# Optimization experiments

Hardware: AMD Instinct MI355X
Metric: run time of the kernel (lower is better)

Reference implementation:

```python
"""One inference step of a hybrid streaming encoder trunk (DEPTH layers) for two request groups sharing one set of weights.

Per layer (pre-RMSNorm, plain residual adds):
  xn = RMSNorm(x)
  z  = xn @ w_in   (single combined projection; columns split among all mixers and the merge gates)
  branch A: gated linear attention (GLA, 4 heads, dk=DK, dv=DV, low-rank data-dependent decay, per-token causal)
  branch B: short gated convolution  B * conv3(C * h)  (depthwise width-3, causal)
  branch C: cross-attention (4 heads) into 256 memory tokens
  each branch -> own D_MODEL-wide projection, merged by per-channel sigmoid gates from xn, then one output projection
  x = x + w_out(merge);  x = x + SwiGLU(RMSNorm(x))
Final RMSNorm on the trunk output.

Inputs:
  x_prompt (BATCH, SEQ, D_MODEL), x_sample (DEC_BATCH, DEC_SEQ, D_MODEL)
  state_gla   (DEPTH, DEC_BATCH, GLA_HEADS, GLA_DK, GLA_DV)  carried GLA matrix state
  cache_conv  (DEPTH, DEC_BATCH, CONV_K-1, CONV_W)          last 2 conv input rows (C*h)
  cache_mem_k (DEPTH, DEC_BATCH, N_MEM, XA_HEADS, XA_DH)     memory keys
  cache_mem_v (DEPTH, DEC_BATCH, N_MEM, XA_HEADS, XA_DH)     memory values
  mem_prompt  (BATCH, N_MEM, D_MODEL)
Output tuple:
  (y_prompt (BATCH, SEQ, D_MODEL),
   y_sample (DEC_BATCH, DEC_SEQ, D_MODEL),
   state_gla_prompt   (DEPTH, BATCH, GLA_HEADS, GLA_DK, GLA_DV),
   cache_conv_prompt  (DEPTH, BATCH, CONV_K-1, CONV_W),
   cache_mem_k_prompt (DEPTH, BATCH, N_MEM, XA_HEADS, XA_DH),
   cache_mem_v_prompt (DEPTH, BATCH, N_MEM, XA_HEADS, XA_DH),
   state_gla_sample   (DEPTH, DEC_BATCH, GLA_HEADS, GLA_DK, GLA_DV),
   cache_conv_sample  (DEPTH, DEC_BATCH, CONV_K-1, CONV_W))
"""
import jax, jax.numpy as jnp
from jax import lax
import numpy as np

D_MODEL = 4096
BATCH = 2
SEQ = 8192
DEPTH = 1
DEC_BATCH = 32
DEC_SEQ = 64

CHUNK = 64
GLA_BLOCK = CHUNK // 4
GLA_HEADS = 4
GLA_K = D_MODEL // 4
GLA_V = D_MODEL // 2
GLA_DK = GLA_K // GLA_HEADS
GLA_DV = GLA_V // GLA_HEADS
GATE_RANK = 16
GATE_NORM = 16.0
CONV_W = D_MODEL // 4
CONV_K = 3
XA_HEADS = 4
XA_W = D_MODEL // 4
XA_DH = XA_W // XA_HEADS
N_MEM = 256
D_FF = ((8 * D_MODEL + 3 * 256 - 1) // (3 * 256)) * 256
N_BRANCH = 3
IN_COLS = 2 * GLA_K + 2 * GLA_V + GATE_RANK + 3 * CONV_W + XA_W + N_BRANCH * D_MODEL
EPS = 1e-6


def _rmsnorm(x, g):
    xf = x.astype(jnp.float32)
    y = xf * lax.rsqrt(jnp.mean(xf * xf, axis=-1, keepdims=True) + EPS)
    return (y * g.astype(jnp.float32)).astype(x.dtype)


def _gla(q, k, v, log_a, s0):
    """Exact GLA recurrence S_t = diag(a_t) S_{t-1} + k_t v_t^T, o_t = q_t^T S_t, in blocks of GLA_BLOCK.
    q,k,log_a: (B,T,H,DK); v: (B,T,H,DV); s0: (B,H,DK,DV). Returns o (B,T,H,DV), S_T (float32)."""
    B, T, H, _ = q.shape
    DV = v.shape[-1]
    pad = (-T) % GLA_BLOCK
    nb = (T + pad) // GLA_BLOCK

    def blk(a):
        a = jnp.pad(a.astype(jnp.float32), ((0, 0), (0, pad), (0, 0), (0, 0)))
        return jnp.moveaxis(a.reshape(B, nb, GLA_BLOCK, H, a.shape[-1]), 1, 0)

    qb, kb, vb, gb = blk(q), blk(k), blk(v), blk(log_a)
    b = jnp.cumsum(gb, axis=2)
    b_last = b[:, :, -1]
    q_in = qb * jnp.exp(b)
    k_in = kb * jnp.exp(-b)
    k_out = kb * jnp.exp(b_last[:, :, None] - b)
    mask = jnp.tril(jnp.ones((GLA_BLOCK, GLA_BLOCK), dtype=bool))
    scores = jnp.where(mask, jnp.einsum('nbthk,nbshk->nbhts', q_in, k_in), 0.0)
    o_intra = jnp.einsum('nbhts,nbshv->nbthv', scores, vb)

    def step(S, inp):
        qi, ko, vv, bl = inp
        o = jnp.einsum('bthk,bhkv->bthv', qi, S)
        S = jnp.exp(bl)[..., None] * S + jnp.einsum('bshk,bshv->bhkv', ko, vv)
        return S, o

    S, o_inter = lax.scan(step, s0.astype(jnp.float32), (q_in, k_out, vb, b_last))
    o = jnp.moveaxis(o_intra + o_inter, 0, 1).reshape(B, T + pad, H, DV)[:, :T]
    return o.astype(v.dtype), S


def _mem_kv(mem, g_mem, w_mem_kv):
    B, M, _ = mem.shape
    k, v = jnp.split(_rmsnorm(mem, g_mem) @ w_mem_kv, 2, axis=-1)
    return k.reshape(B, M, XA_HEADS, XA_DH), v.reshape(B, M, XA_HEADS, XA_DH)


def _layer(x, s0, buf, mem_k, mem_v, g_mix, w_in, w_a2, b_a, g_gla_out, w_gla_o, w_conv, w_conv_o,
           w_xa_o, b_merge, w_out, g_ffn, w_ffn_gate, w_ffn_up, w_ffn_down):
    B, T, _ = x.shape
    xn = _rmsnorm(x, g_mix)
    z = xn @ w_in
    sizes = (GLA_K, GLA_K, GLA_V, GATE_RANK, GLA_V, CONV_W, CONV_W, CONV_W, XA_W, D_MODEL, D_MODEL, D_MODEL)
    q, k, v, a_lr, r, cb, cc, ch, xq, m0, m1, m2 = jnp.split(z, list(np.cumsum(sizes)[:-1]), axis=-1)

    q = q.reshape(B, T, GLA_HEADS, GLA_DK) * (GLA_DK ** -0.5)
    k = k.reshape(B, T, GLA_HEADS, GLA_DK)
    v = v.reshape(B, T, GLA_HEADS, GLA_DV)
    log_a = (jax.nn.log_sigmoid((a_lr @ w_a2 + b_a).astype(jnp.float32)) / GATE_NORM).reshape(B, T, GLA_HEADS, GLA_DK)
    o, s_new = _gla(q, k, v, log_a, s0)
    o = _rmsnorm(o, g_gla_out).reshape(B, T, GLA_V) * jax.nn.silu(r)
    y_gla = o @ w_gla_o

    u = cc * ch
    full = jnp.concatenate([buf.astype(u.dtype), u], axis=1)
    conv = sum(full[:, j:j + T] * w_conv[j] for j in range(CONV_K))
    new_buf = full[:, -(CONV_K - 1):]
    y_conv = (cb * conv) @ w_conv_o

    xq = xq.reshape(B, T, XA_HEADS, XA_DH)
    s = jnp.einsum('bthd,bmhd->bhtm', xq, mem_k).astype(jnp.float32) * (XA_DH ** -0.5)
    p = jax.nn.softmax(s, axis=-1).astype(x.dtype)
    y_xa = jnp.einsum('bhtm,bmhd->bthd', p, mem_v).reshape(B, T, XA_W) @ w_xa_o

    mixed = (jax.nn.sigmoid(m0 + b_merge[0]) * y_gla + jax.nn.sigmoid(m1 + b_merge[1]) * y_conv
             + jax.nn.sigmoid(m2 + b_merge[2]) * y_xa)
    x = x + mixed @ w_out

    hn = _rmsnorm(x, g_ffn)
    x = x + (jax.nn.silu(hn @ w_ffn_gate) * (hn @ w_ffn_up)) @ w_ffn_down
    return x, s_new.astype(s0.dtype), new_buf.astype(buf.dtype)


def setup_inputs(seed: int = 0) -> dict:
    key = jax.random.key(seed)
    ks = jax.random.split(key, 32)
    f32 = jnp.float32
    nrm = lambda k, shape, s: jax.random.normal(k, shape, f32) * s
    gain = lambda k, shape: 1.0 + 0.02 * jax.random.normal(k, shape, f32)
    L = DEPTH
    return {
        "x_prompt": nrm(ks[0], (BATCH, SEQ, D_MODEL), 1.0),
        "x_sample": nrm(ks[1], (DEC_BATCH, DEC_SEQ, D_MODEL), 1.0),
        "state_gla": nrm(ks[2], (L, DEC_BATCH, GLA_HEADS, GLA_DK, GLA_DV), 1.0),
        "cache_conv": nrm(ks[3], (L, DEC_BATCH, CONV_K - 1, CONV_W), 1.0),
        "cache_mem_k": nrm(ks[4], (L, DEC_BATCH, N_MEM, XA_HEADS, XA_DH), 1.0),
        "cache_mem_v": nrm(ks[5], (L, DEC_BATCH, N_MEM, XA_HEADS, XA_DH), 1.0),
        "mem_prompt": nrm(ks[6], (BATCH, N_MEM, D_MODEL), 1.0),
        "g_mix": gain(ks[7], (L, D_MODEL)),
        "w_in": nrm(ks[8], (L, D_MODEL, IN_COLS), D_MODEL ** -0.5),
        "w_a2": nrm(ks[9], (L, GATE_RANK, GLA_K), GATE_RANK ** -0.5),
        "b_a": nrm(ks[10], (L, GLA_K), 0.1),
        "g_gla_out": gain(ks[11], (L, GLA_DV)),
        "w_gla_o": nrm(ks[12], (L, GLA_V, D_MODEL), GLA_V ** -0.5),
        "w_conv": nrm(ks[13], (L, CONV_K, CONV_W), CONV_K ** -0.5),
        "w_conv_o": nrm(ks[14], (L, CONV_W, D_MODEL), CONV_W ** -0.5),
        "w_xa_o": nrm(ks[15], (L, XA_W, D_MODEL), XA_W ** -0.5),
        "g_mem": gain(ks[16], (L, D_MODEL)),
        "w_mem_kv": nrm(ks[17], (L, D_MODEL, 2 * XA_W), D_MODEL ** -0.5),
        "b_merge": nrm(ks[18], (L, N_BRANCH, D_MODEL), 0.1),
        "w_out": nrm(ks[19], (L, D_MODEL, D_MODEL), D_MODEL ** -0.5),
        "g_ffn": gain(ks[20], (L, D_MODEL)),
        "w_ffn_gate": nrm(ks[21], (L, D_MODEL, D_FF), D_MODEL ** -0.5),
        "w_ffn_up": nrm(ks[22], (L, D_MODEL, D_FF), D_MODEL ** -0.5),
        "w_ffn_down": nrm(ks[23], (L, D_FF, D_MODEL), D_FF ** -0.5),
        "g_final": gain(ks[24], (D_MODEL,)),
    }


def reference(x_prompt, x_sample, state_gla, cache_conv, cache_mem_k, cache_mem_v, mem_prompt,
              g_mix, w_in, w_a2, b_a, g_gla_out, w_gla_o, w_conv, w_conv_o, w_xa_o, g_mem, w_mem_kv,
              b_merge, w_out, g_ffn, w_ffn_gate, w_ffn_up, w_ffn_down, g_final):
    bp = x_prompt.shape[0]
    hp, hs = x_prompt, x_sample
    gla_p, conv_p, mk_p, mv_p, gla_s, conv_s = [], [], [], [], [], []
    for l in range(DEPTH):
        lw = (g_mix[l], w_in[l], w_a2[l], b_a[l], g_gla_out[l], w_gla_o[l], w_conv[l], w_conv_o[l],
              w_xa_o[l], b_merge[l], w_out[l], g_ffn[l], w_ffn_gate[l], w_ffn_up[l], w_ffn_down[l])
        mk, mv = _mem_kv(mem_prompt, g_mem[l], w_mem_kv[l])
        s0 = jnp.zeros((bp, GLA_HEADS, GLA_DK, GLA_DV), state_gla.dtype)
        buf0 = jnp.zeros((bp, CONV_K - 1, CONV_W), cache_conv.dtype)
        hp, sp, bufp = _layer(hp, s0, buf0, mk, mv, *lw)
        hs, ss, bufs = _layer(hs, state_gla[l], cache_conv[l], cache_mem_k[l], cache_mem_v[l], *lw)
        gla_p.append(sp); conv_p.append(bufp); mk_p.append(mk); mv_p.append(mv)
        gla_s.append(ss); conv_s.append(bufs)
    y_prompt = _rmsnorm(hp, g_final)
    y_sample = _rmsnorm(hs, g_final)
    return (y_prompt, y_sample, jnp.stack(gla_p), jnp.stack(conv_p), jnp.stack(mk_p), jnp.stack(mv_p),
            jnp.stack(gla_s), jnp.stack(conv_s))
```

## Files before the change

kernel.hip:

```cpp
#include <hip/hip_runtime.h>
#include <cstdio>
#include <cstdint>

namespace pg8 {
#define PG8_LAS __attribute__((address_space(3)))
typedef unsigned short bf16_t;
typedef short bf16x8 __attribute__((ext_vector_type(8)));
typedef float f32x4 __attribute__((ext_vector_type(4)));
typedef unsigned u32x4 __attribute__((ext_vector_type(4)));
constexpr int BM = 256, BK = 64, HALF = 128, HTB = HALF * BK * 2  , STAGE_BYTES = 8 * HTB, NXCD = 8, WGM = 8;

__host__ __device__ __forceinline__ int lds_byte(int r, int c) { const int st = (r >> 4) * 2 + (c >> 5), rr = r & 15, cc = c & 31, ob = rr * 64 + cc * 2; return st * 1024 + (ob ^ (((ob >> 9) & 1) << 5)); }
__host__ __device__ __forceinline__ void stage_rc(int b, int& R, int& C) { const int st = b / 1024, sb = b % 1024, swz = sb ^ (((sb >> 9) & 1) << 5); R = (st >> 1) * 16 + swz / 64; C = (st & 1) * 32 + (swz % 64) / 2; }
__host__ __device__ __forceinline__ int perm32(int rho) { const int n = rho >> 4, i = rho & 15; return 8 * (i >> 2) + 4 * n + (i & 3); }

struct Unit { int pm, pn, prob; const char* a; const char* b; };

struct Prob { const char* A; const char* B; int nM, nN; };
struct MultiOrder {
    Prob p[4]; int np, G, c; size_t tstep;
    __host__ __device__ void init(int K, int G_, int c_) { np = 0; G = G_; c = c_; tstep = (size_t)BM * K * 2; }
    __host__ __device__ void add(const void* A, const void* B, int M, int N) { p[np].A = (const char*)A; p[np].B = (const char*)B; p[np].nM = M / BM; p[np].nN = N / BM; ++np; }
    __host__ __device__ bool next(int i, Unit& u) const {
        long L = (long)i * G + c; if (c < 0) return false;
#pragma unroll
        for (int q = 0; q < 4; ++q) { if (q >= np) break;
            const int nM = p[q].nM, nN = p[q].nN, nwg = nM * nN;
            if (L < nwg) {
                int wgid = (int)L; { const int qq = nwg / NXCD, r = nwg % NXCD, xcd = wgid % NXCD, off = wgid / NXCD; wgid = (xcd < r ? xcd * (qq + 1) : r * (qq + 1) + (xcd - r) * qq) + off; }
                const int nig = WGM * nN, gid = wgid / nig, fm = gid * WGM, gsz = (nM - fm) < WGM ? (nM - fm) : WGM;
                u.pm = fm + ((wgid % nig) % gsz); u.pn = (wgid % nig) / gsz; u.prob = q;
                u.a = p[q].A + (size_t)u.pm * tstep; u.b = p[q].B + (size_t)u.pn * tstep; return true; }
            L -= nwg; }
        return false;
    }
    __device__ __forceinline__ void a_ready(const Unit&) const {}
    __device__ __forceinline__ void done(const Unit&) const {}
};
struct StaticOrder : MultiOrder {
    __host__ __device__ void init1(const void* A, const void* B, int M, int N, int K, int G_, int c_) { init(K, G_, c_); add(A, B, M, N); }
};

typedef __bf16 bf16x2_t __attribute__((ext_vector_type(2)));
typedef float f32x2_t __attribute__((ext_vector_type(2)));
__device__ __forceinline__ unsigned cvt_pk_bf16(float lo, float hi) { const f32x2_t f = {lo, hi}; const bf16x2_t b = __builtin_convertvector(f, bf16x2_t); return __builtin_bit_cast(unsigned, b); }

template <class Epi, class Sched, bool ALIGN_EPI = false, bool SP2 = false>
__device__ __forceinline__ void gemm_phase(PG8_LAS unsigned char* lds, const int K, const Sched& S, const Epi& E) {
    int tid_ = threadIdx.x; asm volatile("" : "+v"(tid_)); const int tid = tid_, wid = __builtin_amdgcn_readfirstlane(tid >> 6), lane = tid & 63, wr = wid >> 2, wc = wid & 3, fr = lane & 15, fq = lane >> 4;
    const int nt = K / BK;
    unsigned voffA[2], voffB[2];
#pragma unroll
    for (int i = 0; i < 2; ++i) { int R, C; stage_rc(tid * 16 + i * 8192, R, C); const int Rb = Epi::PERM ? ((R & ~31) + perm32(R & 31)) : R;
        voffA[i] = (unsigned)(R * K + C) * 2u; voffB[i] = (unsigned)(Rb * K + C) * 2u; }
    const size_t kstep = (size_t)(BK * 2);
    const size_t hstep = (size_t)HALF * K * 2;
    const unsigned ldsw = (unsigned)wid * 1024u;
    const int aoff = lds_byte(wr * 64 + fr, fq * 8), boff = lds_byte(wc * 32 + fr, fq * 8);
#define PG8_SA(b, h) (((b) * 2 + (h)) * HTB)
#define PG8_SB(b, h) ((4 + (b) * 2 + (h)) * HTB)
#define PG8_STAGE(bufoff, gbase, voff) do { _Pragma("unroll") for (int _i = 0; _i < 2; ++_i) \
        __builtin_amdgcn_global_load_lds((const unsigned*)((const char*)(gbase) + (voff)[_i]), (PG8_LAS unsigned*)(lds + (bufoff) + ldsw + _i * 8192), 16, 0, 0); } while (0)
#define PG8_LDA(dst, b, h) do { _Pragma("unroll") for (int m = 0; m < 4; ++m) _Pragma("unroll") for (int k = 0; k < 2; ++k) dst[m][k] = *(const PG8_LAS bf16x8*)(lds + PG8_SA(b, h) + aoff + m * 2048 + k * 1024); } while (0)
#define PG8_LDB(dst, b, h) do { _Pragma("unroll") for (int n = 0; n < 2; ++n) _Pragma("unroll") for (int k = 0; k < 2; ++k) dst[n][k] = *(const PG8_LAS bf16x8*)(lds + PG8_SB(b, h) + boff + n * 2048 + k * 1024); } while (0)
#define PG8_MMA(ai, bj, At, Bt) do { __builtin_amdgcn_s_setprio(1); _Pragma("unroll") for (int m = 0; m < 4; ++m) _Pragma("unroll") for (int n = 0; n < 2; ++n) _Pragma("unroll") for (int k = 0; k < 2; ++k) \
        acc[ai][bj][m][n] = __builtin_amdgcn_mfma_f32_16x16x32_bf16(Bt[n][k], At[m][k], acc[ai][bj][m][n], 0, 0, 0); __builtin_amdgcn_s_setprio(0); } while (0)
#define PG8_WAIT_V(n) asm volatile("s_waitcnt vmcnt(" #n ")" ::: "memory")
#define PG8_WAIT_L(n) asm volatile("s_waitcnt lgkmcnt(" #n ")" ::: "memory")
#define PG8_BAR __builtin_amdgcn_s_barrier()
#define PG8_SCHED __builtin_amdgcn_sched_barrier(0)
    Unit cur, nxt; int ui = 0;
    if (!S.next(0, cur)) return;
    f32x4 acc[2][2][4][2];
#pragma unroll
    for (int a = 0; a < 2; ++a)
#pragma unroll
        for (int b = 0; b < 2; ++b)
#pragma unroll
            for (int m = 0; m < 4; ++m)
#pragma unroll
                for (int n = 0; n < 2; ++n) acc[a][b][m][n] = (f32x4){0.f, 0.f, 0.f, 0.f};
    bf16x8 At[4][2], B0[2][2], B1[2][2];
    const char* cA = cur.a; const char* cB = cur.b;
    S.a_ready(cur);
    if constexpr (SP2) {
        PG8_STAGE(PG8_SB(0, 0), cB, voffB); PG8_STAGE(PG8_SB(0, 1), cB + hstep, voffB); PG8_STAGE(PG8_SA(0, 0), cA, voffA); PG8_STAGE(PG8_SA(0, 1), cA + hstep, voffA);
        if (wr == 1) PG8_BAR;
        PG8_WAIT_V(2); PG8_BAR;
        PG8_STAGE(PG8_SB(1, 0), cB + kstep, voffB); PG8_STAGE(PG8_SA(1, 0), cA + kstep, voffA); PG8_STAGE(PG8_SB(1, 1), cB + hstep + kstep, voffB);
        PG8_WAIT_V(6); PG8_BAR;
    } else {
        PG8_STAGE(PG8_SB(0, 0), cB, voffB); PG8_STAGE(PG8_SA(0, 0), cA, voffA); PG8_STAGE(PG8_SB(0, 1), cB + hstep, voffB); PG8_STAGE(PG8_SA(0, 1), cA + hstep, voffA);
        if (wr == 1) PG8_BAR;
        PG8_WAIT_V(4); PG8_BAR;
        PG8_STAGE(PG8_SB(1, 0), cB + kstep, voffB); PG8_STAGE(PG8_SA(1, 0), cA + kstep, voffA); PG8_STAGE(PG8_SB(1, 1), cB + hstep + kstep, voffB);
        PG8_WAIT_V(6); PG8_BAR;
    }
    for (;;) {
        const bool has_next = S.next(ui + 1, nxt);
        const char* nA = has_next ? nxt.a : cA; const char* nB = has_next ? nxt.b : cB;
        for (int t = 0; t < nt; t += 2) {
            const bool last = (t == nt - 2);
            const char* a1 = cA + (size_t)(t + 1) * kstep;
            const char* a2 = last ? nA : cA + (size_t)(t + 2) * kstep; const char* b2 = last ? nB : cB + (size_t)(t + 2) * kstep;
            const char* a3 = a2 + kstep; const char* b3 = b2 + kstep;
            if (last && has_next) S.a_ready(nxt);
            if constexpr (Epi::KHOOK) { if (t == 32 || t == 48) E.khook(acc, cur, t == 32 ? 0 : 1, wr, wc, fr, fq); }
            if constexpr (SP2) {
            PG8_LDB(B0, 0, 0); PG8_LDB(B1, 0, 1); PG8_SCHED; PG8_LDA(At, 0, 0); PG8_STAGE(PG8_SA(1, 1), a1 + hstep, voffA);
            PG8_WAIT_V(8); PG8_WAIT_L(0); PG8_BAR; PG8_MMA(0, 0, At, B0); PG8_MMA(0, 1, At, B1); PG8_BAR; PG8_SCHED;
            PG8_LDA(At, 0, 1); PG8_STAGE(PG8_SB(0, 0), b2, voffB); PG8_STAGE(PG8_SB(0, 1), b2 + hstep, voffB); PG8_STAGE(PG8_SA(0, 0), a2, voffA);
            PG8_WAIT_V(8); PG8_WAIT_L(0); PG8_BAR; PG8_MMA(1, 0, At, B0); PG8_MMA(1, 1, At, B1); PG8_BAR; PG8_SCHED;
            PG8_LDB(B0, 1, 0); PG8_LDB(B1, 1, 1); PG8_SCHED; PG8_LDA(At, 1, 0); PG8_STAGE(PG8_SA(0, 1), a2 + hstep, voffA);
            PG8_WAIT_V(8); PG8_WAIT_L(0); PG8_BAR; PG8_MMA(0, 0, At, B0); PG8_MMA(0, 1, At, B1); PG8_BAR; PG8_SCHED;
            PG8_LDA(At, 1, 1); PG8_STAGE(PG8_SB(1, 0), b3, voffB); PG8_STAGE(PG8_SB(1, 1), b3 + hstep, voffB); PG8_STAGE(PG8_SA(1, 0), a3, voffA);
            PG8_WAIT_V(8); PG8_WAIT_L(0); PG8_BAR; PG8_MMA(1, 0, At, B0); PG8_MMA(1, 1, At, B1); PG8_BAR; PG8_SCHED;
            } else {
            PG8_LDB(B0, 0, 0); PG8_SCHED; PG8_LDA(At, 0, 0); PG8_STAGE(PG8_SA(1, 1), a1 + hstep, voffA);
            PG8_WAIT_L(8); PG8_BAR; PG8_WAIT_L(0); PG8_MMA(0, 0, At, B0); PG8_BAR; PG8_SCHED;
            PG8_LDB(B1, 0, 1); PG8_STAGE(PG8_SB(0, 0), b2, voffB);
            PG8_BAR; PG8_WAIT_L(0); PG8_MMA(0, 1, At, B1); PG8_BAR;
            PG8_LDA(At, 0, 1); PG8_STAGE(PG8_SA(0, 0), a2, voffA);
            PG8_BAR; PG8_WAIT_L(0); PG8_MMA(1, 0, At, B0); PG8_BAR; PG8_SCHED;
            PG8_STAGE(PG8_SB(0, 1), b2 + hstep, voffB);
            PG8_WAIT_V(6); PG8_BAR; PG8_MMA(1, 1, At, B1); PG8_BAR;
            PG8_LDB(B0, 1, 0); PG8_SCHED; PG8_LDA(At, 1, 0); PG8_STAGE(PG8_SA(0, 1), a2 + hstep, voffA);
            PG8_WAIT_L(8); PG8_BAR; PG8_WAIT_L(0); PG8_MMA(0, 0, At, B0); PG8_BAR; PG8_SCHED;
            PG8_LDB(B1, 1, 1); PG8_STAGE(PG8_SB(1, 0), b3, voffB);
            PG8_BAR; PG8_WAIT_L(0); PG8_MMA(0, 1, At, B1); PG8_BAR;
            PG8_LDA(At, 1, 1); PG8_STAGE(PG8_SA(1, 0), a3, voffA);
            PG8_BAR; PG8_WAIT_L(0); PG8_MMA(1, 0, At, B0); PG8_BAR; PG8_SCHED;
            PG8_STAGE(PG8_SB(1, 1), b3 + hstep, voffB);
            PG8_WAIT_V(6); PG8_BAR; PG8_MMA(1, 1, At, B1); PG8_BAR;
            }
        }
        if constexpr (ALIGN_EPI) { if (wr == 0) PG8_BAR; }
        E(acc, cur, wr, wc, fr, fq); S.done(cur);
        if (!has_next) break;
#pragma unroll
        for (int a = 0; a < 2; ++a)
#pragma unroll
            for (int b = 0; b < 2; ++b)
#pragma unroll
                for (int m = 0; m < 4; ++m)
#pragma unroll
                    for (int n = 0; n < 2; ++n) acc[a][b][m][n] = (f32x4){0.f, 0.f, 0.f, 0.f};
        cur = nxt; cA = nA; cB = nB; ++ui;
        if constexpr (ALIGN_EPI) { if (wr == 1) PG8_BAR; }
    }
    PG8_WAIT_V(0);
    if constexpr (!ALIGN_EPI) { if (wr == 0) PG8_BAR; }
    PG8_BAR;
#undef PG8_SA
#undef PG8_SB
#undef PG8_STAGE
#undef PG8_LDA
#undef PG8_LDB
#undef PG8_MMA
#undef PG8_WAIT_V
#undef PG8_WAIT_L
#undef PG8_BAR
#undef PG8_SCHED
}
}

constexpr int NWAVES = 8, NTHR = NWAVES * 64;
constexpr int DM = 4096, TP = 2 * 8192, TS = 32 * 64, T = TP + TS;
constexpr int SEQP = 8192, NCHK = T / 64, NCHK_P = TP / 64;
constexpr int GK = 1024, GV = 2048, DK = 256, DV = 512, NH = 4, RANK = 16;
constexpr int CW = 1024, XW = 1024, XDH = 256, NMEM = 256, DFF = 11008;
constexpr int IN_COLS = 22544;
constexpr int ZS_LD = 10240, G_LD = 12288;
constexpr int ZQ = 0, ZK = 1024, ZV = 2048, ZR = 4096, ZCB = 6144, ZCC = 7168, ZCH = 8192, ZXQ = 9216;
constexpr int NIN_T = 22784;
constexpr int NGU_T = 22016;
constexpr float EPS = 1e-6f;
constexpr size_t O_Y = 0, O_SGP = 75497472, O_CCP = 76546048, O_MKP = 76550144, O_MVP = 77074432, O_SGS = 77598720, O_CCS = 94375936;
constexpr size_t MiB = 1u << 20;
constexpr size_t WS_CTL = 0, CTL_ZERO_BYTES = 1 * MiB;
constexpr size_t WS_RA = 1 * MiB;
constexpr size_t WS_DS0 = WS_RA, WS_DSS = WS_RA + 128 * MiB;
constexpr size_t WS_WBR = 180 * MiB, WS_WOUT = 212 * MiB, WS_WKV = 244 * MiB;
constexpr size_t WS_ZS = 260 * MiB;
constexpr size_t WS_MIX = WS_ZS, WS_HN = WS_ZS + 144 * MiB;
constexpr size_t WS_GATES = 620 * MiB;
constexpr size_t WS_DS1 = 1052 * MiB;
constexpr size_t WS_MKV = 1180 * MiB;
constexpr size_t WS_ALR = 1214 * MiB, WS_MEMN = 1216 * MiB, WS_AOUT = 1220 * MiB, WS_WDN = 1222 * MiB;
constexpr size_t WS_VT = 1308 * MiB;
constexpr size_t WS_KINT = 1380 * MiB;
constexpr size_t WS_MVT = 1416 * MiB;
constexpr size_t WS_END = 1433 * MiB;
constexpr size_t OY_XN = 0, OY_BR = (size_t)T * DM * 2;

constexpr int CW_BAR = 4096;
constexpr int RING_BYTES = 131072, LDSCTL_OFF = RING_BYTES, MISC_OFF = LDSCTL_OFF + 320, LDS_BYTES = 147456;

#define GAS __attribute__((address_space(1)))
#define LAS __attribute__((address_space(3)))
typedef unsigned short bf16;
typedef unsigned v4u __attribute__((ext_vector_type(4)));
typedef unsigned v2u __attribute__((ext_vector_type(2)));
typedef float f32x4 __attribute__((ext_vector_type(4)));
#define LDS_WAIT() asm volatile("s_waitcnt lgkmcnt(0)" ::: "memory")
#define VM_WAIT() asm volatile("s_waitcnt vmcnt(0)" ::: "memory")
__device__ __forceinline__ float bf_lo(unsigned w) { return __uint_as_float(w << 16); }
__device__ __forceinline__ float bf_hi(unsigned w) { return __uint_as_float(w & 0xffff0000u); }
__device__ __forceinline__ float bf1(bf16 b) { return __uint_as_float(((unsigned)b) << 16); }
__device__ __forceinline__ unsigned pk2(float lo, float hi) { return pg8::cvt_pk_bf16(lo, hi); }
__device__ __forceinline__ bf16 f2bf1(float f) { return (bf16)(pg8::cvt_pk_bf16(f, 0.f) & 0xffffu); }
__device__ __forceinline__ void unpack8(const v4u w, float (&f)[8]) { f[0] = bf_lo(w.x); f[1] = bf_hi(w.x); f[2] = bf_lo(w.y); f[3] = bf_hi(w.y); f[4] = bf_lo(w.z); f[5] = bf_hi(w.z); f[6] = bf_lo(w.w); f[7] = bf_hi(w.w); }
__device__ __forceinline__ v4u pack8(const float (&f)[8]) { v4u w; w.x = pk2(f[0], f[1]); w.y = pk2(f[2], f[3]); w.z = pk2(f[4], f[5]); w.w = pk2(f[6], f[7]); return w; }
__device__ __forceinline__ float sigmoidf_(float x) { return __builtin_amdgcn_rcpf(1.f + __expf(-x)); }
__device__ __forceinline__ float wave_sum(float v) {
#pragma unroll
    for (int o = 1; o < 64; o <<= 1) v += __shfl_xor(v, o);
    return v;
}
__device__ __forceinline__ float wave_max(float v) {
#pragma unroll
    for (int o = 1; o < 64; o <<= 1) v = fmaxf(v, __shfl_xor(v, o));
    return v;
}

#define XB_TMO      128
#define XB_XCNT(j)  (256  + 64 * (j))
#define XB_XSUB(j)  (1280 + 64 * (j))
#define XB_XGEN(j)  (2304 + 64 * (j))
#define XB_TOP      3328
#define XB_TOPGEN   3392
#define XCD_BAR_WORDS 3456
#define XB_SPIN_CAP (1u << 22)
__device__ __forceinline__ unsigned xb_ld(unsigned* p)              { return __hip_atomic_load(p, __ATOMIC_RELAXED, __HIP_MEMORY_SCOPE_AGENT); }
__device__ __forceinline__ unsigned xb_add(unsigned* p, unsigned v) { return __hip_atomic_fetch_add(p, v, __ATOMIC_RELAXED, __HIP_MEMORY_SCOPE_AGENT); }
__device__ __forceinline__ unsigned xb_xcc_id() { return (unsigned)__builtin_amdgcn_s_getreg((3 << 11) | 20) & 0xFu; }
#define XB_SPIN(cond, bar) do { unsigned _sp = 0; while (cond) { __builtin_amdgcn_s_sleep(1); \
    if ((++_sp & 255u) == 0u) { if (xb_ld(&(bar)[XB_TMO])) break; if (_sp > XB_SPIN_CAP) { atomicAdd(&(bar)[XB_TMO], 1u); break; } } } } while (0)
struct XcdBarrier { unsigned* bar; unsigned x; volatile LAS unsigned* st; };
__device__ __forceinline__ XcdBarrier xcd_barrier_post(unsigned* bar, volatile LAS unsigned* st) {
    XcdBarrier b; b.bar = bar; b.x = xb_xcc_id(); b.st = st;
    if (threadIdx.x == 0) (void)xb_add(&bar[XB_XCNT(b.x)], 1u);
    return b;
}
__device__ __forceinline__ void xcd_barrier_complete(unsigned* bar, unsigned x, unsigned& nloc, unsigned& nx) {
    const unsigned G = gridDim.x * gridDim.y * gridDim.z;
    unsigned sum, cnt, mine, sp = 0u;
    for (;;) {
        sum = 0u; cnt = 0u; mine = 0u;
#pragma unroll
        for (unsigned j = 0; j < 16; ++j) { const unsigned c = xb_ld(&bar[XB_XCNT(j)]); sum += c; cnt += (c > 0u) ? 1u : 0u; mine = (j == x) ? c : mine; }
        if (sum == G) break;
        __builtin_amdgcn_s_sleep(1);
        if ((++sp & 255u) == 0u) { if (xb_ld(&bar[XB_TMO])) break; if (sp > XB_SPIN_CAP) { atomicAdd(&bar[XB_TMO], 1u); break; } }
    }
    nloc = mine > 0u ? mine : 1u; nx = cnt > 0u ? cnt : 1u;
}
__device__ __forceinline__ void xcd_barrier(const XcdBarrier& b) {
    asm volatile("s_waitcnt vmcnt(0)" ::: "memory");
    __syncthreads();
    if (threadIdx.x == 0) {
        unsigned* bar = b.bar;
        __builtin_amdgcn_s_waitcnt(0);
        unsigned nloc = b.st[0], nx = b.st[1];
        if (nloc == 0u) { xcd_barrier_complete(bar, b.x, nloc, nx); b.st[0] = nloc; b.st[1] = nx; }
        const unsigned old = xb_add(&bar[XB_XSUB(b.x)], 1u);
        const unsigned gen = old / nloc;
        if (old + 1u == (gen + 1u) * nloc) {
            __builtin_amdgcn_fence(__ATOMIC_RELEASE, "agent");
            asm volatile("s_waitcnt vmcnt(0)" ::: "memory");
            const unsigned og = xb_add(&bar[XB_TOP], 1u);
            const unsigned tg = og / nx;
            if (og + 1u == (tg + 1u) * nx) xb_add(&bar[XB_TOPGEN], 1u);
            else XB_SPIN(xb_ld(&bar[XB_TOPGEN]) == tg, bar);
            __builtin_amdgcn_fence(__ATOMIC_ACQUIRE, "agent");
            xb_add(&bar[XB_XGEN(b.x)], 1u);
            asm volatile("s_waitcnt vmcnt(0)" ::: "memory");
        } else {
            XB_SPIN(xb_ld(&bar[XB_XGEN(b.x)]) == gen, bar);
            __builtin_amdgcn_fence(__ATOMIC_ACQUIRE, "agent");
            asm volatile("s_waitcnt vmcnt(0)" ::: "memory");
        }
    }
    __syncthreads();
}

struct Frame {
    LAS unsigned char* lds;
    int wave, vcu, G;
    const float* in[25];
    float* out; unsigned char* ws;
};
enum InIdx { I_XP = 0, I_XS, I_SGLA, I_CCONV, I_CMK, I_CMV, I_MEMP, I_GMIX, I_WIN, I_WA2, I_BA, I_GGLA, I_WGLAO, I_WCONV, I_WCONVO, I_WXAO, I_GMEM, I_WMEMKV, I_BMERGE, I_WOUT, I_GFFN, I_WFG, I_WFU, I_WFD, I_GFINAL };

__device__ __forceinline__ const float* xrow_ptr(const Frame& F, int row) { return row < TP ? F.in[I_XP] + (size_t)row * DM : F.in[I_XS] + (size_t)(row - TP) * DM; }
__device__ __forceinline__ void chunk_seq(int ci, int& seq, int& cis) { if (ci < NCHK_P) { seq = ci >> 7; cis = ci & 127; } else { seq = 2 + (ci - NCHK_P); cis = 0; } }
__device__ __forceinline__ bf16* slot_ptr(const Frame& F, int ci, int h) {
    if (ci < 128) return (bf16*)(F.ws + WS_DS0) + ((size_t)(ci * NH + h) << 17);
    if (ci < 256) return (bf16*)(F.ws + WS_DS1) + ((size_t)((ci - 128) * NH + h) << 17);
    return (bf16*)(F.ws + WS_DSS) + ((size_t)((ci - 256) * NH + h) << 17);
}

__device__ __forceinline__ void tr_item(const float* Wp, size_t ldw, int nvalid, float scale, bf16* WTp, size_t ldt, LAS float* scr, int lane) {
    const int n = lane & 31;
#pragma unroll 8
    for (int i = 0; i < 32; ++i) { const int kk = 2 * i + (lane >> 5); scr[kk * 33 + n] = (n < nvalid) ? Wp[(size_t)kk * ldw + n] * scale : 0.f; }
    LDS_WAIT(); asm volatile("" ::: "memory");
    const int c = lane & 7;
#pragma unroll
    for (int j = 0; j < 4; ++j) { const int nn = (lane >> 3) + 8 * j; const LAS float* s = scr + (8 * c) * 33 + nn;
        v4u o; o.x = pk2(s[0 * 33], s[1 * 33]); o.y = pk2(s[2 * 33], s[3 * 33]); o.z = pk2(s[4 * 33], s[5 * 33]); o.w = pk2(s[6 * 33], s[7 * 33]);
        *(v4u*)(WTp + (size_t)nn * ldt + 8 * c) = o; }
    LDS_WAIT(); asm volatile("" ::: "memory");
}
__device__ __forceinline__ void rms_row_to_bf16(const float* xrow, const float* g, bf16* orow, int lane) {
    const f32x4* xr = (const f32x4*)xrow + lane; const f32x4* gr = (const f32x4*)g + lane;
    f32x4 v[16]; float s = 0.f;
#pragma unroll
    for (int j = 0; j < 16; ++j) { v[j] = xr[64 * j]; s += (v[j].x * v[j].x + v[j].y * v[j].y) + (v[j].z * v[j].z + v[j].w * v[j].w); }
    const float rstd = rsqrtf(wave_sum(s) * (1.f / DM) + EPS);
    v2u* o8 = (v2u*)orow + lane;
#pragma unroll
    for (int j = 0; j < 16; ++j) { const f32x4 gg = gr[64 * j]; v2u w; w.x = pk2(v[j].x * rstd * gg.x, v[j].y * rstd * gg.y); w.y = pk2(v[j].z * rstd * gg.z, v[j].w * rstd * gg.w); o8[64 * j] = w; }
}

namespace pg8 {
struct EpiZ {
    static constexpr bool PERM = true, KHOOK = false;
    bf16_t* zs; float* alr; bf16_t* gates; const float* bmerge; bf16_t* vT; float* outk; float* outv; bf16_t* mkv; bf16_t* mvT;
    __device__ __forceinline__ void operator()(const f32x4 (&acc)[2][2][4][2], const Unit& u, int wr, int wc, int fr, int fq) const {
        const int row0 = u.pm * BM + wr * 64 + fr;
        if (u.prob == 1) {
            const int col0 = u.pn * BM + wc * 32 + 8 * fq;
#pragma unroll
            for (int ai = 0; ai < 2; ++ai)
#pragma unroll
                for (int m = 0; m < 4; ++m) { bf16_t* rowp = vT + (size_t)(row0 + ai * HALF + m * 16) * T + col0;
#pragma unroll
                    for (int bj = 0; bj < 2; ++bj) { const f32x4 v0 = acc[ai][bj][m][0], v1 = acc[ai][bj][m][1];
                        u32x4 w; w.x = cvt_pk_bf16(v0[0], v0[1]); w.y = cvt_pk_bf16(v0[2], v0[3]); w.z = cvt_pk_bf16(v1[0], v1[1]); w.w = cvt_pk_bf16(v1[2], v1[3]);
                        *(u32x4*)(rowp + bj * HALF) = w; } }
        } else if (u.prob == 3) {
            const int col0 = wc * 32 + 8 * fq; bf16_t* tb = mvT + (size_t)(u.pn * NH + u.pm) * 65536;
#pragma unroll
            for (int ai = 0; ai < 2; ++ai)
#pragma unroll
                for (int m = 0; m < 4; ++m) { bf16_t* rowp = tb + (size_t)(wr * 64 + fr + ai * HALF + m * 16) * 256 + col0;
#pragma unroll
                    for (int bj = 0; bj < 2; ++bj) { const f32x4 v0 = acc[ai][bj][m][0], v1 = acc[ai][bj][m][1];
                        u32x4 w; w.x = cvt_pk_bf16(v0[0], v0[1]); w.y = cvt_pk_bf16(v0[2], v0[3]); w.z = cvt_pk_bf16(v1[0], v1[1]); w.w = cvt_pk_bf16(v1[2], v1[3]);
                        *(u32x4*)(rowp + bj * HALF) = w; } }
        } else if (u.prob == 2) {
            const int col0 = u.pn * BM + wc * 32 + 8 * fq;
            float* ob = col0 < 1024 ? outk + col0 : outv + (col0 - 1024);
#pragma unroll
            for (int ai = 0; ai < 2; ++ai)
#pragma unroll
                for (int m = 0; m < 4; ++m) { const int row = row0 + ai * HALF + m * 16;
#pragma unroll
                    for (int bj = 0; bj < 2; ++bj) { const f32x4 v0 = acc[ai][bj][m][0], v1 = acc[ai][bj][m][1];
                        float* op = ob + (size_t)row * 1024 + bj * HALF; *(f32x4*)op = v0; *(f32x4*)(op + 4) = v1;
                        u32x4 w; w.x = cvt_pk_bf16(v0[0], v0[1]); w.y = cvt_pk_bf16(v0[2], v0[3]); w.z = cvt_pk_bf16(v1[0], v1[1]); w.w = cvt_pk_bf16(v1[2], v1[3]);
                        *(u32x4*)(mkv + (size_t)row * 2048 + col0 + bj * HALF) = w; } }
        } else if (u.pn < 40) {
            const int col0 = u.pn * BM + wc * 32 + 8 * fq;
#pragma unroll
            for (int ai = 0; ai < 2; ++ai)
#pragma unroll
                for (int m = 0; m < 4; ++m) { bf16_t* rowp = zs + (size_t)(row0 + ai * HALF + m * 16) * ZS_LD + col0;
#pragma unroll
                    for (int bj = 0; bj < 2; ++bj) { const f32x4 v0 = acc[ai][bj][m][0], v1 = acc[ai][bj][m][1];
                        u32x4 w; w.x = cvt_pk_bf16(v0[0], v0[1]); w.y = cvt_pk_bf16(v0[2], v0[3]); w.z = cvt_pk_bf16(v1[0], v1[1]); w.w = cvt_pk_bf16(v1[2], v1[3]);
                        *(u32x4*)(rowp + bj * HALF) = w; } }
        } else if (u.pn == 40) {
            if (wc == 0 && fq < 2) {
#pragma unroll
                for (int ai = 0; ai < 2; ++ai)
#pragma unroll
                    for (int m = 0; m < 4; ++m) { float* rp = alr + (size_t)(row0 + ai * HALF + m * 16) * RANK + 8 * fq;
                        *(f32x4*)rp = acc[ai][0][m][0]; *(f32x4*)(rp + 4) = acc[ai][0][m][1]; }
            }
        } else {
            const int col0 = (u.pn - 41) * BM + wc * 32 + 8 * fq;
            f32x4 bv[2][2];
#pragma unroll
            for (int bj = 0; bj < 2; ++bj)
#pragma unroll
                for (int n = 0; n < 2; ++n) bv[bj][n] = *(const f32x4*)(bmerge + col0 + bj * HALF + 4 * n);
#pragma unroll
            for (int ai = 0; ai < 2; ++ai)
#pragma unroll
                for (int m = 0; m < 4; ++m) { bf16_t* rowp = gates + (size_t)(row0 + ai * HALF + m * 16) * G_LD + col0;
#pragma unroll
                    for (int bj = 0; bj < 2; ++bj) { f32x4 v0 = acc[ai][bj][m][0] + bv[bj][0], v1 = acc[ai][bj][m][1] + bv[bj][1];
#pragma unroll
                        for (int j = 0; j < 4; ++j) { v0[j] = sigmoidf_(v0[j]); v1[j] = sigmoidf_(v1[j]); }
                        u32x4 w; w.x = cvt_pk_bf16(v0[0], v0[1]); w.y = cvt_pk_bf16(v0[2], v0[3]); w.z = cvt_pk_bf16(v1[0], v1[1]); w.w = cvt_pk_bf16(v1[2], v1[3]);
                        *(u32x4*)(rowp + bj * HALF) = w; } }
        }
    }
};
struct EpiMix {
    static constexpr bool PERM = true, KHOOK = true;
    const bf16_t* gates; bf16_t* mixed;
    __device__ __forceinline__ void khook(f32x4 (&acc)[2][2][4][2], const Unit& u, int seg, int wr, int wc, int fr, int fq) const {
        const unsigned char* gb0 = (const unsigned char*)gates + ((size_t)(u.pm * BM + wr * 64) * G_LD + seg * DM + u.pn * BM + wc * 32) * 2;
        const unsigned lo = (unsigned)(fr * G_LD + 8 * fq) * 2u;
#pragma unroll
        for (int ai = 0; ai < 2; ++ai)
#pragma unroll
            for (int m = 0; m < 4; ++m) {
                u32x4 ga[2], gb[2];
#pragma unroll
                for (int bj = 0; bj < 2; ++bj) { const unsigned char* p = gb0 + (size_t)((ai * HALF + m * 16) * G_LD + bj * HALF) * 2; ga[bj] = *(const u32x4*)(p + lo); gb[bj] = *(const u32x4*)(p + DM * 2 + lo); }
#pragma unroll
                for (int bj = 0; bj < 2; ++bj) { float a[8], b[8]; unpack8(ga[bj], a); unpack8(gb[bj], b);
#pragma unroll
                    for (int j = 0; j < 4; ++j) { acc[ai][bj][m][0][j] *= a[j] * __builtin_amdgcn_rcpf(fmaxf(b[j], 1e-30f)); acc[ai][bj][m][1][j] *= a[4 + j] * __builtin_amdgcn_rcpf(fmaxf(b[4 + j], 1e-30f)); } }
                __builtin_amdgcn_sched_barrier(0);
            }
    }
    __device__ __forceinline__ void operator()(const f32x4 (&acc)[2][2][4][2], const Unit& u, int wr, int wc, int fr, int fq) const {
        const int row0 = u.pm * BM + wr * 64 + fr, col0 = u.pn * BM + wc * 32 + 8 * fq;
#pragma unroll
        for (int ai = 0; ai < 2; ++ai)
#pragma unroll
            for (int m = 0; m < 4; ++m) { const size_t row = (size_t)(row0 + ai * HALF + m * 16);
#pragma unroll
                for (int bj = 0; bj < 2; ++bj) { float g[8]; unpack8(*(const u32x4*)(gates + row * G_LD + 2 * DM + col0 + bj * HALF), g);
                    const f32x4 v0 = acc[ai][bj][m][0], v1 = acc[ai][bj][m][1];
                    u32x4 w; w.x = cvt_pk_bf16(v0[0] * g[0], v0[1] * g[1]); w.y = cvt_pk_bf16(v0[2] * g[2], v0[3] * g[3]); w.z = cvt_pk_bf16(v1[0] * g[4], v1[1] * g[5]); w.w = cvt_pk_bf16(v1[2] * g[6], v1[3] * g[7]);
                    *(u32x4*)(mixed + row * DM + col0 + bj * HALF) = w; } }
    }
};
struct EpiX1 {
    static constexpr bool PERM = false, KHOOK = false;
    const float* xp; const float* xs; float* out;
    __device__ __forceinline__ void operator()(const f32x4 (&acc)[2][2][4][2], const Unit& u, int wr, int wc, int fr, int fq) const {
        const int row0 = u.pm * BM + wr * 64 + fr, col0 = u.pn * BM + wc * 32 + 4 * fq;
#pragma unroll
        for (int ai = 0; ai < 2; ++ai)
#pragma unroll
            for (int m = 0; m < 4; ++m) { const int row = row0 + ai * HALF + m * 16; const float* xr = (row < TP ? xp + (size_t)row * DM : xs + (size_t)(row - TP) * DM) + col0; float* orow = out + (size_t)row * DM + col0;
#pragma unroll
                for (int bj = 0; bj < 2; ++bj)
#pragma unroll
                    for (int n = 0; n < 2; ++n) *(f32x4*)(orow + bj * HALF + n * 16) = *(const f32x4*)(xr + bj * HALF + n * 16) + acc[ai][bj][m][n]; }
    }
};
struct EpiGU {
    static constexpr bool PERM = true, KHOOK = false;
    bf16_t* h;
    __device__ __forceinline__ void operator()(const f32x4 (&acc)[2][2][4][2], const Unit& u, int wr, int wc, int fr, int fq) const {
        const int row0 = u.pm * BM + wr * 64 + fr, col0 = u.pn * HALF + wc * 32 + 8 * fq;
#pragma unroll
        for (int ai = 0; ai < 2; ++ai)
#pragma unroll
            for (int m = 0; m < 4; ++m) { float o[8];
#pragma unroll
                for (int n = 0; n < 2; ++n)
#pragma unroll
                    for (int j = 0; j < 4; ++j) { const float gt = acc[ai][0][m][n][j], up = acc[ai][1][m][n][j]; o[4 * n + j] = gt * sigmoidf_(gt) * up; }
                u32x4 w; w.x = cvt_pk_bf16(o[0], o[1]); w.y = cvt_pk_bf16(o[2], o[3]); w.z = cvt_pk_bf16(o[4], o[5]); w.w = cvt_pk_bf16(o[6], o[7]);
                *(u32x4*)(h + (size_t)(row0 + ai * HALF + m * 16) * DFF + col0) = w; }
    }
};
struct EpiDown {
    static constexpr bool PERM = false, KHOOK = false;
    float* out;
    __device__ __forceinline__ void operator()(const f32x4 (&acc)[2][2][4][2], const Unit& u, int wr, int wc, int fr, int fq) const {
        const int row0 = u.pm * BM + wr * 64 + fr, col0 = u.pn * BM + wc * 32 + 4 * fq;
#pragma unroll
        for (int ai = 0; ai < 2; ++ai)
#pragma unroll
            for (int m = 0; m < 4; ++m) { float* orow = out + (size_t)(row0 + ai * HALF + m * 16) * DM + col0;
#pragma unroll
                for (int bj = 0; bj < 2; ++bj)
#pragma unroll
                    for (int n = 0; n < 2; ++n) { f32x4* p = (f32x4*)(orow + bj * HALF + n * 16); *p = *p + acc[ai][bj][m][n]; } }
    }
};
}

__device__ __forceinline__ v4u ldg16(const unsigned char* ubase, unsigned off) { return *(const v4u*)(ubase + off); }
__device__ __forceinline__ void stg16(unsigned char* ubase, unsigned off, v4u v) { *(v4u*)(ubase + off) = v; }
__device__ __forceinline__ void win_map(int drow, int& src, int& nvalid, float& scale) {
    nvalid = 32; scale = 1.f;
    if (drow < 4096) { src = drow; if (drow < 1024) scale = 0.0625f; }
    else if (drow < 10240) { src = drow + 16; if (drow >= ZXQ) scale = 0.0625f; }
    else if (drow == 10240) { src = 4096; nvalid = 16; }
    else if (drow < 10496) { src = 0; nvalid = 0; }
    else src = drow - 240;
}
__device__ __forceinline__ void ph0_prologue(Frame& F) {
    int tid_ = threadIdx.x; asm volatile("" : "+v"(tid_)); const int tid = tid_, lane = tid & 63; (void)lane;
    LAS float* scr = (LAS float*)(F.lds + F.wave * 16384);
    const int gw = F.vcu * NWAVES + F.wave, NGW = F.G * NWAVES;
    bf16* Wint = (bf16*)(F.ws + WS_RA); bf16* Wbr = (bf16*)(F.ws + WS_WBR); bf16* Wout = (bf16*)(F.ws + WS_WOUT); bf16* Wkv = (bf16*)(F.ws + WS_WKV);
    constexpr int I_IN = (NIN_T / 32) * 64, I_GLA = 128 * 32, I_CV = 128 * 16, I_XA = 128 * 16, I_OUT = 128 * 64, I_KV = 64 * 64;
    constexpr int NITEMS = I_IN + I_GLA + I_CV + I_XA + I_OUT + I_KV;
    for (int it = gw; it < NITEMS; it += NGW) {
        int r = it;
        if (r < I_IN) { const int nb = r >> 6, kb = r & 63; int src, nv; float sc; win_map(nb * 32, src, nv, sc);
            tr_item(F.in[I_WIN] + (size_t)(kb * 64) * IN_COLS + src, IN_COLS, nv, sc, Wint + (size_t)(nb * 32) * DM + kb * 64, DM, scr, lane); continue; } r -= I_IN;
        if (r < I_GLA) { const int nb = r >> 5, kb = r & 31;
            tr_item(F.in[I_WGLAO] + (size_t)(kb * 64) * DM + nb * 32, DM, 32, 1.f, Wbr + (size_t)(nb * 32) * DM + kb * 64, DM, scr, lane); continue; } r -= I_GLA;
        if (r < I_CV) { const int nb = r >> 4, kb = r & 15;
            tr_item(F.in[I_WCONVO] + (size_t)(kb * 64) * DM + nb * 32, DM, 32, 1.f, Wbr + (size_t)(nb * 32) * DM + 2048 + kb * 64, DM, scr, lane); continue; } r -= I_CV;
        if (r < I_XA) { const int nb = r >> 4, kb = r & 15;
            tr_item(F.in[I_WXAO] + (size_t)(kb * 64) * DM + nb * 32, DM, 32, 1.f, Wbr + (size_t)(nb * 32) * DM + 3072 + kb * 64, DM, scr, lane); continue; } r -= I_XA;
        if (r < I_OUT) { const int nb = r >> 6, kb = r & 63;
            tr_item(F.in[I_WOUT] + (size_t)(kb * 64) * DM + nb * 32, DM, 32, 1.f, Wout + (size_t)(nb * 32) * DM + kb * 64, DM, scr, lane); continue; } r -= I_OUT;
        { const int nb = r >> 6, kb = r & 63;
            tr_item(F.in[I_WMEMKV] + (size_t)(kb * 64) * 2048 + nb * 32, 2048, 32, 1.f, Wkv + (size_t)(nb * 32) * DM + kb * 64, DM, scr, lane); }
    }
    bf16* xn = (bf16*)((unsigned char*)F.out + OY_XN); bf16* memn = (bf16*)(F.ws + WS_MEMN);
    for (int m = gw; m < T + 512; m += NGW) {
        if (m < T) rms_row_to_bf16(xrow_ptr(F, m), F.in[I_GMIX], xn + (size_t)m * DM, lane);
        else rms_row_to_bf16(F.in[I_MEMP] + (size_t)(m - T) * DM, F.in[I_GMEM], memn + (size_t)(m - T) * DM, lane);
    }
    bf16* mkv = (bf16*)(F.ws + WS_MKV);
    const int gt = F.vcu * NTHR + tid, NGT = F.G * NTHR;
    for (int i = gt; i < 32 * 256 * 256; i += NGT) {
        const int row = i >> 8, c4 = i & 255;
        const f32x4 v = *((const f32x4*)(F.in[I_CMK]) + (size_t)row * 256 + c4);
        v2u w; w.x = pk2(v.x, v.y); w.y = pk2(v.z, v.w);
        *(v2u*)(mkv + (size_t)(512 + row) * 2048 + c4 * 4) = w;
    }
    bf16* mvT = (bf16*)(F.ws + WS_MVT);
    for (int it = gw; it < 32 * 128; it += NGW) { const int b = it >> 7, nb = (it >> 2) & 31, kb = it & 3;
        tr_item(F.in[I_CMV] + (size_t)b * 262144 + (size_t)(kb * 64) * 1024 + nb * 32, 1024, 32, 1.f, mvT + (size_t)(2 + b) * 262144 + (size_t)(nb * 32) * 256 + kb * 64, 256, scr, lane); }
}

__device__ __forceinline__ void ph_g0(Frame& F) {
    int tid_ = threadIdx.x; asm volatile("" : "+v"(tid_)); const int tid = tid_, lane = tid & 63; (void)lane;
    bf16* zs = (bf16*)(F.ws + WS_ZS); const float* alr = (const float*)(F.ws + WS_ALR); float* Aout = (float*)(F.ws + WS_AOUT); bf16* kinT = (bf16*)(F.ws + WS_KINT);
    LAS float* alr_s = (LAS float*)F.lds; LAS float* tot = alr_s + 64 * 16;
    const int c = tid & 127, tg = tid >> 7;
    for (int unit = F.vcu; unit < NCHK * 8; unit += F.G) {
        const int ci = unit >> 3, ch = (unit & 7) * 128 + c;
        __syncthreads();
        if (tid < 256) *(LAS f32x4*)(alr_s + tid * 4) = *(const f32x4*)(alr + (size_t)ci * 64 * RANK + tid * 4);
        float w[16];
#pragma unroll
        for (int r = 0; r < 16; ++r) w[r] = F.in[I_WA2][r * GK + ch];
        const float ba = F.in[I_BA][ch];
        __syncthreads();
        float Bl[16]; float run = 0.f;
#pragma unroll
        for (int tt = 0; tt < 16; ++tt) { const LAS float* ar = alr_s + (tg * 16 + tt) * 16; float x = ba;
#pragma unroll
            for (int r = 0; r < 16; ++r) x += ar[r] * w[r];
            const float ls = fminf(x, 0.f) - log1pf(__expf(-fabsf(x)));
            run += ls * 0.0625f; Bl[tt] = run; }
        tot[tg * 128 + c] = run;
        __syncthreads();
        float off = 0.f, blast = 0.f;
#pragma unroll
        for (int g = 0; g < 4; ++g) { const float tv = tot[g * 128 + c]; blast += tv; if (g < tg) off += tv; }
        bf16 kt[16];
#pragma unroll
        for (int tt = 0; tt < 16; ++tt) { const float B = Bl[tt] + off; const size_t row = (size_t)ci * 64 + tg * 16 + tt;
            bf16* qp = zs + row * ZS_LD + ZQ + ch; bf16* kp = zs + row * ZS_LD + ZK + ch;
            const bf16 kn = f2bf1(bf1(*kp) * __expf(-B)); kt[tt] = kn;
            *qp = f2bf1(bf1(*qp) * __expf(B)); *kp = kn; }
        { v4u w0, w1; w0.x = kt[0] | ((unsigned)kt[1] << 16); w0.y = kt[2] | ((unsigned)kt[3] << 16); w0.z = kt[4] | ((unsigned)kt[5] << 16); w0.w = kt[6] | ((unsigned)kt[7] << 16);
          w1.x = kt[8] | ((unsigned)kt[9] << 16); w1.y = kt[10] | ((unsigned)kt[11] << 16); w1.z = kt[12] | ((unsigned)kt[13] << 16); w1.w = kt[14] | ((unsigned)kt[15] << 16);
          bf16* ktp = kinT + (size_t)ch * T + ci * 64 + tg * 16; *(v4u*)ktp = w0; *(v4u*)(ktp + 8) = w1; }
        if (tg == 0) Aout[(size_t)ci * GK + ch] = __expf(blast);
    }
}
__device__ __forceinline__ void ph_conv(Frame& F) {
    int tid_ = threadIdx.x; asm volatile("" : "+v"(tid_)); const int tid = tid_, lane = tid & 63; (void)lane;
    const bf16* zs = (const bf16*)(F.ws + WS_ZS); bf16* br = (bf16*)((unsigned char*)F.out + OY_BR);
    const int gt = F.vcu * NTHR + tid, NGT = F.G * NTHR;
    for (int item = gt; item < T * 128; item += NGT) {
        const int row = item >> 7, c8 = (item & 127) * 8;
        int t, Tlen, sb; if (row < TP) { t = row & (SEQP - 1); Tlen = SEQP; sb = -1; } else { t = (row - TP) & 63; Tlen = 64; sb = (row - TP) >> 6; }
        float u[3][8];
#pragma unroll
        for (int d = 0; d < 3; ++d) {
            if (t - d >= 0) { float a[8], b[8]; unpack8(*(const v4u*)(zs + (size_t)(row - d) * ZS_LD + ZCC + c8), a); unpack8(*(const v4u*)(zs + (size_t)(row - d) * ZS_LD + ZCH + c8), b);
#pragma unroll
                for (int j = 0; j < 8; ++j) u[d][j] = a[j] * b[j]; }
            else if (sb >= 0) { const float* bp = F.in[I_CCONV] + ((size_t)sb * 2 + (t - d + 2)) * CW + c8;
#pragma unroll
                for (int j = 0; j < 8; ++j) u[d][j] = bp[j]; }
            else {
#pragma unroll
                for (int j = 0; j < 8; ++j) u[d][j] = 0.f; }
        }
        float cb[8], o[8]; unpack8(*(const v4u*)(zs + (size_t)row * ZS_LD + ZCB + c8), cb);
        const float* wc = F.in[I_WCONV] + c8;
#pragma unroll
        for (int j = 0; j < 8; ++j) o[j] = cb[j] * (u[2][j] * wc[j] + u[1][j] * wc[CW + j] + u[0][j] * wc[2 * CW + j]);
        *(v4u*)(br + (size_t)row * DM + 2048 + c8) = pack8(o);
        if (t >= Tlen - 2) { float* ob = (sb < 0) ? F.out + O_CCP + ((size_t)(row >> 13) * 2 + (t - (Tlen - 2))) * CW + c8 : F.out + O_CCS + ((size_t)sb * 2 + (t - (Tlen - 2))) * CW + c8;
#pragma unroll
            for (int j = 0; j < 8; ++j) ob[j] = u[0][j]; }
    }
}
typedef short bf16x8 __attribute__((ext_vector_type(8)));
__device__ __forceinline__ bf16x8 ldfrag(const unsigned char* ubase, unsigned off) { return *(const bf16x8*)(ubase + off); }
__device__ __forceinline__ void ph_g1(Frame& F) {
    int tid_ = threadIdx.x; asm volatile("" : "+v"(tid_)); const int tid = tid_, lane = tid & 63, fr = lane & 15, fq = lane >> 4, w = F.wave;
    const unsigned lrow = (unsigned)(fr * T + 8 * fq) * 2u;
    for (int unit = F.vcu; unit < NCHK * NH; unit += F.G) {
        const int ci = unit >> 2, h = unit & 3;
        const unsigned char* vb = F.ws + WS_VT + ((size_t)(h * DV + 64 * w) * T + ci * 64) * 2;
        const unsigned char* kb = F.ws + WS_KINT + ((size_t)(h * DK) * T + ci * 64) * 2;
        unsigned char* slot = (unsigned char*)slot_ptr(F, ci, h);
        const float* Ap = (const float*)(F.ws + WS_AOUT) + (size_t)ci * GK + h * DK;
        bf16x8 fv[4][2];
#pragma unroll
        for (int n = 0; n < 4; ++n)
#pragma unroll
            for (int ks = 0; ks < 2; ++ks) fv[n][ks] = ldfrag(vb + (size_t)(16 * n) * T * 2 + ks * 64, lrow);
#pragma unroll 1
        for (int qd = 0; qd < 4; ++qd) {
            bf16x8 fk[4][2]; f32x4 acc[4][4];
#pragma unroll
            for (int c = 0; c < 4; ++c)
#pragma unroll
                for (int ks = 0; ks < 2; ++ks) fk[c][ks] = ldfrag(kb + (size_t)(64 * qd + 16 * c) * T * 2 + ks * 64, lrow);
#pragma unroll
            for (int n = 0; n < 4; ++n)
#pragma unroll
                for (int c = 0; c < 4; ++c) { acc[n][c] = (f32x4){0.f, 0.f, 0.f, 0.f};
#pragma unroll
                    for (int ks = 0; ks < 2; ++ks) acc[n][c] = __builtin_amdgcn_mfma_f32_16x16x32_bf16(fk[c][ks], fv[n][ks], acc[n][c], 0, 0, 0); }
#pragma unroll
            for (int c = 0; c < 4; ++c) { const int dk0 = 64 * qd + 16 * c + 4 * fq; const f32x4 A = *(const f32x4*)(Ap + dk0);
#pragma unroll
                for (int n = 0; n < 4; ++n) { const f32x4 v = acc[n][c] * A; v2u o; o.x = pk2(v[0], v[1]); o.y = pk2(v[2], v[3]);
                    *(v2u*)(slot + ((size_t)(64 * w + 16 * n + fr) * DK + dk0) * 2) = o; } }
        }
    }
}
__device__ __forceinline__ void ph_xattn(Frame& F) {
    int tid_ = threadIdx.x; asm volatile("" : "+v"(tid_)); const int tid = tid_, lane = tid & 63, fr = lane & 15, fq = lane >> 4, w = F.wave;
    const unsigned zrow = (unsigned)(fr * ZS_LD + 8 * fq) * 2u, krow = (unsigned)(fr * 2048 + 8 * fq) * 2u, vrow = (unsigned)(fr * 256 + 4 * fq) * 2u;
    for (int pu = F.vcu; pu < NCHK * NH / 2; pu += F.G) {
        const int unit = 2 * pu + (w >> 2), ci = unit >> 2, h = unit & 3; int seq, cis; chunk_seq(ci, seq, cis);
        const int t0 = ci * 64 + 16 * (w & 3);
        const unsigned char* qb = F.ws + WS_ZS + ((size_t)t0 * ZS_LD + ZXQ + h * XDH) * 2;
        const unsigned char* kb = F.ws + WS_MKV + ((size_t)seq * 256 * 2048 + h * XDH) * 2;
        const unsigned char* vb = F.ws + WS_MVT + (size_t)(seq * NH + h) * 65536 * 2;
        bf16x8 fqx[8];
#pragma unroll
        for (int ks = 0; ks < 8; ++ks) fqx[ks] = ldfrag(qb + ks * 64, zrow);
        f32x4 sc[16];
#pragma unroll
        for (int c = 0; c < 16; ++c) { sc[c] = (f32x4){0.f, 0.f, 0.f, 0.f};
            bf16x8 fk[8];
#pragma unroll
            for (int ks = 0; ks < 8; ++ks) fk[ks] = ldfrag(kb + (size_t)(16 * c) * 4096 + ks * 64, krow);
#pragma unroll
            for (int ks = 0; ks < 8; ++ks) sc[c] = __builtin_amdgcn_mfma_f32_16x16x32_bf16(fk[ks], fqx[ks], sc[c], 0, 0, 0); }
        float mx = -3.0e38f;
#pragma unroll
        for (int c = 0; c < 16; ++c) mx = fmaxf(mx, fmaxf(fmaxf(sc[c][0], sc[c][1]), fmaxf(sc[c][2], sc[c][3])));
        mx = fmaxf(mx, __shfl_xor(mx, 16)); mx = fmaxf(mx, __shfl_xor(mx, 32));
        float sm = 0.f;
#pragma unroll
        for (int c = 0; c < 16; ++c)
#pragma unroll
            for (int i = 0; i < 4; ++i) { const float e = __expf(sc[c][i] - mx); sc[c][i] = e; sm += e; }
        sm += __shfl_xor(sm, 16); sm += __shfl_xor(sm, 32);
        const float inv = 1.f / sm;
        bf16x8 pb[8];
#pragma unroll
        for (int k2 = 0; k2 < 8; ++k2) { v4u u; u.x = pk2(sc[2 * k2][0] * inv, sc[2 * k2][1] * inv); u.y = pk2(sc[2 * k2][2] * inv, sc[2 * k2][3] * inv);
            u.z = pk2(sc[2 * k2 + 1][0] * inv, sc[2 * k2 + 1][1] * inv); u.w = pk2(sc[2 * k2 + 1][2] * inv, sc[2 * k2 + 1][3] * inv); pb[k2] = __builtin_bit_cast(bf16x8, u); }
        unsigned char* ob = (unsigned char*)F.out + OY_BR + ((size_t)(t0 + fr) * DM + 3072 + h * XDH + 4 * fq) * 2;
#pragma unroll 4
        for (int c = 0; c < 16; ++c) {
            f32x4 oc = (f32x4){0.f, 0.f, 0.f, 0.f};
            v2u va[8], vc[8];
#pragma unroll
            for (int k2 = 0; k2 < 8; ++k2) { const unsigned char* pp = vb + (size_t)(16 * c) * 512 + k2 * 64; va[k2] = *(const v2u*)(pp + vrow); vc[k2] = *(const v2u*)(pp + 32 + vrow); }
#pragma unroll
            for (int k2 = 0; k2 < 8; ++k2) { v4u u; u.x = va[k2].x; u.y = va[k2].y; u.z = vc[k2].x; u.w = vc[k2].y;
                oc = __builtin_amdgcn_mfma_f32_16x16x32_bf16(__builtin_bit_cast(bf16x8, u), pb[k2], oc, 0, 0, 0); }
            v2u ow; ow.x = pk2(oc[0], oc[1]); ow.y = pk2(oc[2], oc[3]); *(v2u*)(ob + c * 32) = ow;
        }
    }
}
__device__ __forceinline__ void ph_g2(Frame& F) {
    int tid_ = threadIdx.x; asm volatile("" : "+v"(tid_)); const int tid = tid_;
    const float* Aout = (const float*)(F.ws + WS_AOUT);
    const int gt = F.vcu * NTHR + tid, NGT = F.G * NTHR;
    for (int item = gt; item < 2 * NH * DV * 32; item += NGT) {
        const int dk8 = item & 31, dv = (item >> 5) & 511, h = (item >> 14) & 3, seq = item >> 16;
        float S[8];
#pragma unroll
        for (int e = 0; e < 8; ++e) S[e] = 0.f;
#pragma unroll 4
        for (int c = 0; c < 128; ++c) { const int ci = seq * 128 + c;
            v4u* sp = (v4u*)(slot_ptr(F, ci, h) + (size_t)dv * DK + dk8 * 8); float d[8]; unpack8(*sp, d); *sp = pack8(S);
            const float* ap = Aout + (size_t)ci * GK + h * DK + dk8 * 8; const f32x4 a0 = *(const f32x4*)ap, a1 = *(const f32x4*)(ap + 4);
            S[0] = a0.x * S[0] + d[0]; S[1] = a0.y * S[1] + d[1]; S[2] = a0.z * S[2] + d[2]; S[3] = a0.w * S[3] + d[3];
            S[4] = a1.x * S[4] + d[4]; S[5] = a1.y * S[5] + d[5]; S[6] = a1.z * S[6] + d[6]; S[7] = a1.w * S[7] + d[7]; }
        float* op = F.out + O_SGP + ((size_t)((seq * NH + h) * DK + dk8 * 8)) * DV + dv;
#pragma unroll
        for (int e = 0; e < 8; ++e) op[(size_t)e * DV] = S[e];
    }
    LAS float* t_s = (LAS float*)F.lds;
    for (int unit = F.vcu; unit < 32 * NH * 8; unit += F.G) {
        const int vb = unit & 7, h = (unit >> 3) & 3, b = unit >> 5; const int ci = NCHK_P + b;
        const size_t so = ((size_t)((b * NH + h) * DK)) * DV + vb * 64;
        const float* s0p = F.in[I_SGLA] + so; float* outp = F.out + O_SGS + so;
        bf16* slot = slot_ptr(F, ci, h) + (size_t)(vb * 64) * DK;
        const float* ap = Aout + (size_t)ci * GK + h * DK;
        __syncthreads();
#pragma unroll
        for (int q = 0; q < 8; ++q) { const int idx = tid + q * NTHR, dk = idx >> 4, d4 = (idx & 15) * 4;
            const f32x4 v = *(const f32x4*)(s0p + (size_t)dk * DV + d4);
            t_s[dk * 65 + d4] = v.x; t_s[dk * 65 + d4 + 1] = v.y; t_s[dk * 65 + d4 + 2] = v.z; t_s[dk * 65 + d4 + 3] = v.w; }
        __syncthreads();
#pragma unroll
        for (int q = 0; q < 4; ++q) { const int idx = tid + q * NTHR, dv = idx >> 5, dk8 = idx & 31;
            v4u* sp = (v4u*)(slot + (size_t)dv * DK + dk8 * 8); float d[8], s[8]; unpack8(*sp, d);
#pragma unroll
            for (int e = 0; e < 8; ++e) s[e] = t_s[(dk8 * 8 + e) * 65 + dv];
            *sp = pack8(s);
            const f32x4 a0 = *(const f32x4*)(ap + dk8 * 8), a1 = *(const f32x4*)(ap + dk8 * 8 + 4); const float a[8] = {a0.x, a0.y, a0.z, a0.w, a1.x, a1.y, a1.z, a1.w};
#pragma unroll
            for (int e = 0; e < 8; ++e) t_s[(dk8 * 8 + e) * 65 + dv] = a[e] * s[e] + d[e]; }
        __syncthreads();
#pragma unroll
        for (int q = 0; q < 8; ++q) { const int idx = tid + q * NTHR, dk = idx >> 4, d4 = (idx & 15) * 4;
            *(f32x4*)(outp + (size_t)dk * DV + d4) = (f32x4){t_s[dk * 65 + d4], t_s[dk * 65 + d4 + 1], t_s[dk * 65 + d4 + 2], t_s[dk * 65 + d4 + 3]}; }
    }
}
__device__ __forceinline__ void ph_g3(Frame& F) {
    int tid_ = threadIdx.x; asm volatile("" : "+v"(tid_)); const int tid = tid_, lane = tid & 63, fr = lane & 15, fq = lane >> 4, w = F.wave;
    constexpr int PP = 144;
    LAS unsigned char* P_s = F.lds; LAS float* red = (LAS float*)(F.lds + 64 * PP);
    const unsigned zrow = (unsigned)(fr * ZS_LD + 8 * fq) * 2u;
    const unsigned srow = (unsigned)(fr * DK + 8 * fq) * 2u;
    const unsigned vrow = (unsigned)(fr * T + 8 * fq) * 2u;
    for (int unit = F.vcu; unit < NCHK * NH; unit += F.G) {
        const int ci = unit >> 2, h = unit & 3;
        const unsigned char* zc = F.ws + WS_ZS + (size_t)ci * 64 * ZS_LD * 2;
        const unsigned char* qb = zc + (ZQ + h * DK) * 2; const unsigned char* kb = zc + (ZK + h * DK) * 2;
        __syncthreads();
        {
            const int a = w >> 1; f32x4 pc[2] = {(f32x4){0.f, 0.f, 0.f, 0.f}, (f32x4){0.f, 0.f, 0.f, 0.f}};
#pragma unroll
            for (int ks = 0; ks < 8; ++ks) { const bf16x8 fqn = ldfrag(qb + (size_t)(16 * a) * ZS_LD * 2 + ks * 64, zrow);
#pragma unroll
                for (int c2 = 0; c2 < 2; ++c2) { const bf16x8 fkn = ldfrag(kb + (size_t)(16 * (2 * (w & 1) + c2)) * ZS_LD * 2 + ks * 64, zrow);
                    pc[c2] = __builtin_amdgcn_mfma_f32_16x16x32_bf16(fkn, fqn, pc[c2], 0, 0, 0); } }
#pragma unroll
            for (int c2 = 0; c2 < 2; ++c2) { const int t = 16 * a + fr, s0 = 16 * (2 * (w & 1) + c2) + 4 * fq; float pv[4];
#pragma unroll
                for (int i = 0; i < 4; ++i) pv[i] = (s0 + i <= t) ? pc[c2][i] : 0.f;
                v2u o; o.x = pk2(pv[0], pv[1]); o.y = pk2(pv[2], pv[3]); *(LAS v2u*)(P_s + t * PP + s0 * 2) = o; }
        }
        __syncthreads();
        f32x4 acc[4][4];
#pragma unroll
        for (int n = 0; n < 4; ++n)
#pragma unroll
            for (int a = 0; a < 4; ++a) acc[n][a] = (f32x4){0.f, 0.f, 0.f, 0.f};
        const unsigned char* sb = (const unsigned char*)slot_ptr(F, ci, h) + (size_t)(64 * w) * DK * 2;
#pragma unroll 2
        for (int ks = 0; ks < 8; ++ks) {
            bf16x8 fs[4], fqn[4];
#pragma unroll
            for (int n = 0; n < 4; ++n) fs[n] = ldfrag(sb + (size_t)(16 * n) * DK * 2 + ks * 64, srow);
#pragma unroll
            for (int a = 0; a < 4; ++a) fqn[a] = ldfrag(qb + (size_t)(16 * a) * ZS_LD * 2 + ks * 64, zrow);
#pragma unroll
            for (int n = 0; n < 4; ++n)
#pragma unroll
                for (int a = 0; a < 4; ++a) acc[n][a] = __builtin_amdgcn_mfma_f32_16x16x32_bf16(fs[n], fqn[a], acc[n][a], 0, 0, 0);
        }
        const unsigned char* vb = F.ws + WS_VT + ((size_t)(h * DV + 64 * w) * T + ci * 64) * 2;
#pragma unroll
        for (int ks = 0; ks < 2; ++ks) {
            bf16x8 fv[4], fp[4];
#pragma unroll
            for (int n = 0; n < 4; ++n) fv[n] = ldfrag(vb + (size_t)(16 * n) * T * 2 + ks * 64, vrow);
#pragma unroll
            for (int a = 0; a < 4; ++a) fp[a] = *(const LAS bf16x8*)(P_s + (16 * a + fr) * PP + ks * 64 + fq * 16);
#pragma unroll
            for (int n = 0; n < 4; ++n)
#pragma unroll
                for (int a = 0; a < 4; ++a) acc[n][a] = __builtin_amdgcn_mfma_f32_16x16x32_bf16(fv[n], fp[a], acc[n][a], 0, 0, 0);
        }
#pragma unroll
        for (int a = 0; a < 4; ++a) { float ss = 0.f;
#pragma unroll
            for (int n = 0; n < 4; ++n) ss += (acc[n][a][0] * acc[n][a][0] + acc[n][a][1] * acc[n][a][1]) + (acc[n][a][2] * acc[n][a][2] + acc[n][a][3] * acc[n][a][3]);
            ss += __shfl_xor(ss, 16); ss += __shfl_xor(ss, 32);
            if (fq == 0) red[(16 * a + fr) * 8 + w] = ss; }
        __syncthreads();
        const unsigned char* rb = zc + (ZR + h * DV + 64 * w) * 2; unsigned char* bb = (unsigned char*)F.out + OY_BR + ((size_t)ci * 64 * DM + h * DV + 64 * w) * 2;
#pragma unroll
        for (int a = 0; a < 4; ++a) { const int t = 16 * a + fr; const LAS f32x4* rp = (const LAS f32x4*)(red + t * 8); const f32x4 r0 = rp[0], r1 = rp[1];
            const float rstd = rsqrtf(((r0.x + r0.y) + (r0.z + r0.w) + (r1.x + r1.y) + (r1.z + r1.w)) * (1.f / DV) + EPS);
#pragma unroll
            for (int n = 0; n < 4; ++n) { const int dvl = 16 * n + 4 * fq; const f32x4 gg = *(const f32x4*)(F.in[I_GGLA] + 64 * w + dvl);
                const v2u rw = *(const v2u*)(rb + (size_t)t * ZS_LD * 2 + dvl * 2); const float rr[4] = {bf_lo(rw.x), bf_hi(rw.x), bf_lo(rw.y), bf_hi(rw.y)}; float o[4];
#pragma unroll
                for (int i = 0; i < 4; ++i) o[i] = acc[n][a][i] * rstd * gg[i] * (rr[i] * sigmoidf_(rr[i]));
                v2u ow; ow.x = pk2(o[0], o[1]); ow.y = pk2(o[2], o[3]); *(v2u*)(bb + (size_t)t * DM * 2 + dvl * 2) = ow; } }
    }
}
__device__ __forceinline__ void ph8_hn_ffnw(Frame& F) {
    int tid_ = threadIdx.x; asm volatile("" : "+v"(tid_)); const int tid = tid_, lane = tid & 63; (void)lane;
    LAS float* scr = (LAS float*)(F.lds + F.wave * 16384);
    const int gw = F.vcu * NWAVES + F.wave, NGW = F.G * NWAVES;
    bf16* Wgu = (bf16*)(F.ws + WS_RA); bf16* Wdn = (bf16*)(F.ws + WS_WDN); bf16* hn = (bf16*)(F.ws + WS_HN);
    constexpr int I_GU = (NGU_T / 32) * 64, I_DN = 128 * 172;
    for (int it = gw; it < I_GU + I_DN; it += NGW) {
        int r = it;
        if (r < I_GU) { const int nb = r >> 6, kb = r & 63, drow = nb * 32, tl = drow >> 8, w = drow & 255;
            const float* W = (w < 128) ? F.in[I_WFG] : F.in[I_WFU]; const int src = tl * 128 + (w & 127);
            tr_item(W + (size_t)(kb * 64) * DFF + src, DFF, 32, 1.f, Wgu + (size_t)drow * DM + kb * 64, DM, scr, lane); continue; } r -= I_GU;
        { const int nb = r / 172, kb = r % 172;
            tr_item(F.in[I_WFD] + (size_t)(kb * 64) * DM + nb * 32, DM, 32, 1.f, Wdn + (size_t)(nb * 32) * DFF + kb * 64, DFF, scr, lane); }
    }
    for (int m = gw; m < T; m += NGW) rms_row_to_bf16(F.out + (size_t)m * DM, F.in[I_GFFN], hn + (size_t)m * DM, lane);
}
__device__ __forceinline__ void ph11_final(Frame& F) {
    int tid_ = threadIdx.x; asm volatile("" : "+v"(tid_)); const int tid = tid_, lane = tid & 63; (void)lane;
    const int gw = F.vcu * NWAVES + F.wave, NGW = F.G * NWAVES;
    for (int m = gw; m < T; m += NGW) {
        f32x4* xr = (f32x4*)(F.out + (size_t)m * DM) + lane; const f32x4* gr = (const f32x4*)F.in[I_GFINAL] + lane;
        f32x4 v[16]; float s = 0.f;
#pragma unroll
        for (int j = 0; j < 16; ++j) { v[j] = xr[64 * j]; s += (v[j].x * v[j].x + v[j].y * v[j].y) + (v[j].z * v[j].z + v[j].w * v[j].w); }
        const float rstd = rsqrtf(wave_sum(s) * (1.f / DM) + EPS);
#pragma unroll
        for (int j = 0; j < 16; ++j) xr[64 * j] = v[j] * rstd * gr[64 * j];
    }
}

#ifndef MK_ONE_LAUNCH
#define MK_ONE_LAUNCH 1
#endif
constexpr int N_PHASES = 12;
struct Args { const float* in[25]; float* out; unsigned char* ws; int ph_lo, ph_hi; };
__global__ void __launch_bounds__(NTHR, 2) fwd_kernel(Args args) {
    extern __shared__ __attribute__((aligned(16))) unsigned char lds[];
    Frame F;
    F.lds = (LAS unsigned char*)lds;
    F.wave = __builtin_amdgcn_readfirstlane((int)threadIdx.x >> 6);
    F.G = gridDim.x; { const int bx = blockIdx.x; F.vcu = (F.G % 8 == 0) ? (bx % 8) * (F.G / 8) + bx / 8 : bx; }
#pragma unroll
    for (int i = 0; i < 25; ++i) F.in[i] = args.in[i];
    F.out = args.out; F.ws = args.ws;
    volatile LAS unsigned* MISC = (volatile LAS unsigned*)(F.lds + MISC_OFF);
    for (int u = threadIdx.x; u < (LDS_BYTES - LDSCTL_OFF) / 4; u += NTHR) ((LAS unsigned*)(F.lds + LDSCTL_OFF))[u] = 0u;
    __syncthreads();
    const int lo = args.ph_lo, hi = args.ph_hi;
    XcdBarrier bar; bar.bar = (unsigned*)(F.ws + WS_CTL) + CW_BAR; bar.x = 0; bar.st = nullptr;
    if (hi - lo > 1) bar = xcd_barrier_post((unsigned*)(F.ws + WS_CTL) + CW_BAR, MISC + 8);
#ifndef PH_MASK
#define PH_MASK 0xfff
#endif
#define IN(k) (((PH_MASK >> (k)) & 1) && lo <= (k) && (k) < hi)
#define SEAM(k) do { if (lo <= (k) && (k) + 1 < hi) xcd_barrier(bar); } while (0)

    if (IN(0)) { ph0_prologue(F); } SEAM(0);

    if (IN(1)) {
        pg8::MultiOrder S; S.init(DM, F.G, (int)blockIdx.x);
        const bf16* xn = (const bf16*)((unsigned char*)F.out + OY_XN); const bf16* Wint = (const bf16*)(F.ws + WS_RA);
        S.add(xn, Wint, T, NIN_T); S.add(Wint + (size_t)2048 * DM, xn, GV, T); S.add(F.ws + WS_MEMN, F.ws + WS_WKV, 512, 2048); S.add(F.ws + WS_WKV + (size_t)1024 * DM * 2, F.ws + WS_MEMN, 1024, 512);
        pg8::EpiZ E{(bf16*)(F.ws + WS_ZS), (float*)(F.ws + WS_ALR), (bf16*)(F.ws + WS_GATES), F.in[I_BMERGE], (bf16*)(F.ws + WS_VT), F.out + O_MKP, F.out + O_MVP, (bf16*)(F.ws + WS_MKV), (bf16*)(F.ws + WS_MVT)};
        pg8::gemm_phase<pg8::EpiZ, pg8::MultiOrder, true, true>(F.lds, DM, S, E);
    } SEAM(1);

    if (IN(2)) { ph_g0(F); ph_conv(F); } SEAM(2);
    if (IN(3)) { ph_g1(F); ph_xattn(F); } SEAM(3);
    if (IN(4)) { ph_g2(F); } SEAM(4);
    if (IN(5)) { ph_g3(F); } SEAM(5);

    if (IN(6)) {
        pg8::StaticOrder S; S.init1((unsigned char*)F.out + OY_BR, F.ws + WS_WBR, T, DM, DM, F.G, (int)blockIdx.x);
        pg8::EpiMix E{(const bf16*)(F.ws + WS_GATES), (bf16*)(F.ws + WS_MIX)};
        pg8::gemm_phase<pg8::EpiMix, pg8::StaticOrder, true, true>(F.lds, DM, S, E);
    } SEAM(6);

    if (IN(7)) {
        pg8::StaticOrder S; S.init1(F.ws + WS_MIX, F.ws + WS_WOUT, T, DM, DM, F.G, (int)blockIdx.x);
        pg8::EpiX1 E{F.in[I_XP], F.in[I_XS], F.out};
        pg8::gemm_phase<pg8::EpiX1, pg8::StaticOrder, true, true>(F.lds, DM, S, E);
    } SEAM(7);

    if (IN(8)) { ph8_hn_ffnw(F); } SEAM(8);

    if (IN(9)) {
        pg8::StaticOrder S; S.init1(F.ws + WS_HN, F.ws + WS_RA, T, NGU_T, DM, F.G, (int)blockIdx.x);
        pg8::EpiGU E{(bf16*)(F.ws + WS_GATES)};
        pg8::gemm_phase<pg8::EpiGU, pg8::StaticOrder, true, true>(F.lds, DM, S, E);
    } SEAM(9);

    if (IN(10)) {
        pg8::StaticOrder S; S.init1(F.ws + WS_GATES, F.ws + WS_WDN, T, DM, DFF, F.G, (int)blockIdx.x);
        pg8::EpiDown E{F.out};
        pg8::gemm_phase<pg8::EpiDown, pg8::StaticOrder, true, true>(F.lds, DFF, S, E);
    } SEAM(10);

    if (IN(11)) { ph11_final(F); }
#undef IN
#undef SEAM
}

extern "C" void kernel_launch(void* const* d_in, const int* in_sizes, int n_in, void* d_out, int out_size, void* d_ws, size_t ws_size, hipStream_t stream) {
    static int grid = 0;
    if (grid == 0) {
        if (n_in != 25 || in_sizes[0] != TP * DM || out_size != 94441472 || ws_size < WS_END) { fprintf(stderr, "kernel_launch: unexpected problem shape (n_in %d, out %d, ws %zu); nothing launched\n", n_in, out_size, ws_size); grid = -1; return; }
        int dev = 0, cus = 0, per_cu = 0;
        if (hipGetDevice(&dev) != hipSuccess || hipDeviceGetAttribute(&cus, hipDeviceAttributeMultiprocessorCount, dev) != hipSuccess) { grid = -1; return; }
        if (hipFuncSetAttribute((const void*)fwd_kernel, hipFuncAttributeMaxDynamicSharedMemorySize, LDS_BYTES) != hipSuccess) { fprintf(stderr, "kernel_launch: hipFuncSetAttribute failed\n"); grid = -1; return; }
        if (hipOccupancyMaxActiveBlocksPerMultiprocessor(&per_cu, (const void*)fwd_kernel, NTHR, LDS_BYTES) != hipSuccess || per_cu < 1) { fprintf(stderr, "kernel_launch: occupancy query says %d blocks per CU\n", per_cu); }
        (void)hipGetLastError();
        grid = cus;
    }
    if (grid < 0) return;
    if (hipMemsetAsync((char*)d_ws + WS_CTL, 0, CTL_ZERO_BYTES, stream) != hipSuccess) return;
    Args a{};
    for (int i = 0; i < 25; ++i) a.in[i] = (const float*)d_in[i];
    a.out = (float*)d_out; a.ws = (unsigned char*)d_ws;
#if MK_ONE_LAUNCH
    a.ph_lo = 0; a.ph_hi = N_PHASES;
    hipLaunchKernelGGL(fwd_kernel, dim3(grid), dim3(NTHR), LDS_BYTES, stream, a);
#else
    for (int p = 0; p < N_PHASES; ++p) { a.ph_lo = p; a.ph_hi = p + 1; hipLaunchKernelGGL(fwd_kernel, dim3(grid), dim3(NTHR), LDS_BYTES, stream, a); }
#endif
}
```

Before: 10.13 ms.

## Drop redundant V and rank columns from main input GEMM, add dedicated decay-rank MFMA pass

Reorders the packed input weight so the main GEMM no longer computes the V columns, which were previously produced twice (also by the transposed V GEMM), and no longer spends a padded 256-wide tile on the 16 low-rank decay columns. Those rank columns now come from a small MFMA pass before the GEMM. The workspace layout shrinks to match. The change also batches loads in the state-scan and gate-divide epilogue, replaces log1pf with a fast log, adds barriers around the k-hook, and factors the FFN weight transpose into a work-stealing helper. These reduce wasted GEMM FLOPs and memory latency, but the extra pass and the many layout edits risk mismatches.

```diff
diff --git a/kernel.hip b/kernel.hip
--- a/kernel.hip
+++ b/kernel.hip
@@ -105,7 +105,8 @@
             const char* a2 = last ? nA : cA + (size_t)(t + 2) * kstep; const char* b2 = last ? nB : cB + (size_t)(t + 2) * kstep;
             const char* a3 = a2 + kstep; const char* b3 = b2 + kstep;
             if (last && has_next) S.a_ready(nxt);
-            if constexpr (Epi::KHOOK) { if (t == 32 || t == 48) E.khook(acc, cur, t == 32 ? 0 : 1, wr, wc, fr, fq); }
+            if constexpr (Epi::KHOOK) { if (t == 32 || t == 48) { if (wr == 0) PG8_BAR;
+                E.khook(acc, cur, t == 32 ? 0 : 1, wr, wc, fr, fq); if (wr == 1) PG8_BAR; } }
             if constexpr (SP2) {
             PG8_LDB(B0, 0, 0); PG8_LDB(B1, 0, 1); PG8_SCHED; PG8_LDA(At, 0, 0); PG8_STAGE(PG8_SA(1, 1), a1 + hstep, voffA);
             PG8_WAIT_V(8); PG8_WAIT_L(0); PG8_BAR; PG8_MMA(0, 0, At, B0); PG8_MMA(0, 1, At, B1); PG8_BAR; PG8_SCHED;
@@ -170,9 +171,9 @@
 constexpr int GK = 1024, GV = 2048, DK = 256, DV = 512, NH = 4, RANK = 16;
 constexpr int CW = 1024, XW = 1024, XDH = 256, NMEM = 256, DFF = 11008;
 constexpr int IN_COLS = 22544;
-constexpr int ZS_LD = 10240, G_LD = 12288;
-constexpr int ZQ = 0, ZK = 1024, ZV = 2048, ZR = 4096, ZCB = 6144, ZCC = 7168, ZCH = 8192, ZXQ = 9216;
-constexpr int NIN_T = 22784;
+constexpr int ZS_LD = 8192, G_LD = 12288;
+constexpr int ZQ = 0, ZK = 1024, ZR = 2048, ZCB = 4096, ZCC = 5120, ZCH = 6144, ZXQ = 7168;
+constexpr int NMAIN = 20480, WV_ROW = 20480, WA_ROW = 22528;
 constexpr int NGU_T = 22016;
 constexpr float EPS = 1e-6f;
 constexpr size_t O_Y = 0, O_SGP = 75497472, O_CCP = 76546048, O_MKP = 76550144, O_MVP = 77074432, O_SGS = 77598720, O_CCS = 94375936;
@@ -183,14 +184,14 @@
 constexpr size_t WS_WBR = 180 * MiB, WS_WOUT = 212 * MiB, WS_WKV = 244 * MiB;
 constexpr size_t WS_ZS = 260 * MiB;
 constexpr size_t WS_MIX = WS_ZS, WS_HN = WS_ZS + 144 * MiB;
-constexpr size_t WS_GATES = 620 * MiB;
-constexpr size_t WS_DS1 = 1052 * MiB;
-constexpr size_t WS_MKV = 1180 * MiB;
-constexpr size_t WS_ALR = 1214 * MiB, WS_MEMN = 1216 * MiB, WS_AOUT = 1220 * MiB, WS_WDN = 1222 * MiB;
-constexpr size_t WS_VT = 1308 * MiB;
-constexpr size_t WS_KINT = 1380 * MiB;
-constexpr size_t WS_MVT = 1416 * MiB;
-constexpr size_t WS_END = 1433 * MiB;
+constexpr size_t WS_GATES = 548 * MiB;
+constexpr size_t WS_DS1 = 980 * MiB;
+constexpr size_t WS_MKV = 1108 * MiB;
+constexpr size_t WS_ALR = 1142 * MiB, WS_MEMN = 1144 * MiB, WS_AOUT = 1148 * MiB, WS_WDN = 1150 * MiB;
+constexpr size_t WS_VT = 1236 * MiB;
+constexpr size_t WS_KINT = 1308 * MiB;
+constexpr size_t WS_MVT = 1344 * MiB;
+constexpr size_t WS_END = 1361 * MiB;
 constexpr size_t OY_XN = 0, OY_BR = (size_t)T * DM * 2;
 
 constexpr int CW_BAR = 4096;
@@ -326,7 +327,7 @@
 namespace pg8 {
 struct EpiZ {
     static constexpr bool PERM = true, KHOOK = false;
-    bf16_t* zs; float* alr; bf16_t* gates; const float* bmerge; bf16_t* vT; float* outk; float* outv; bf16_t* mkv; bf16_t* mvT;
+    bf16_t* zs; bf16_t* gates; const float* bmerge; bf16_t* vT; float* outk; float* outv; bf16_t* mkv; bf16_t* mvT;
     __device__ __forceinline__ void operator()(const f32x4 (&acc)[2][2][4][2], const Unit& u, int wr, int wc, int fr, int fq) const {
         const int row0 = u.pm * BM + wr * 64 + fr;
         if (u.prob == 1) {
@@ -361,7 +362,7 @@
                         float* op = ob + (size_t)row * 1024 + bj * HALF; *(f32x4*)op = v0; *(f32x4*)(op + 4) = v1;
                         u32x4 w; w.x = cvt_pk_bf16(v0[0], v0[1]); w.y = cvt_pk_bf16(v0[2], v0[3]); w.z = cvt_pk_bf16(v1[0], v1[1]); w.w = cvt_pk_bf16(v1[2], v1[3]);
                         *(u32x4*)(mkv + (size_t)row * 2048 + col0 + bj * HALF) = w; } }
-        } else if (u.pn < 40) {
+        } else if (u.pn < 32) {
             const int col0 = u.pn * BM + wc * 32 + 8 * fq;
 #pragma unroll
             for (int ai = 0; ai < 2; ++ai)
@@ -371,16 +372,8 @@
                     for (int bj = 0; bj < 2; ++bj) { const f32x4 v0 = acc[ai][bj][m][0], v1 = acc[ai][bj][m][1];
                         u32x4 w; w.x = cvt_pk_bf16(v0[0], v0[1]); w.y = cvt_pk_bf16(v0[2], v0[3]); w.z = cvt_pk_bf16(v1[0], v1[1]); w.w = cvt_pk_bf16(v1[2], v1[3]);
                         *(u32x4*)(rowp + bj * HALF) = w; } }
-        } else if (u.pn == 40) {
-            if (wc == 0 && fq < 2) {
-#pragma unroll
-                for (int ai = 0; ai < 2; ++ai)
-#pragma unroll
-                    for (int m = 0; m < 4; ++m) { float* rp = alr + (size_t)(row0 + ai * HALF + m * 16) * RANK + 8 * fq;
-                        *(f32x4*)rp = acc[ai][0][m][0]; *(f32x4*)(rp + 4) = acc[ai][0][m][1]; }
-            }
         } else {
-            const int col0 = (u.pn - 41) * BM + wc * 32 + 8 * fq;
+            const int col0 = (u.pn - 32) * BM + wc * 32 + 8 * fq;
             f32x4 bv[2][2];
 #pragma unroll
             for (int bj = 0; bj < 2; ++bj)
@@ -406,18 +399,20 @@
         const unsigned char* gb0 = (const unsigned char*)gates + ((size_t)(u.pm * BM + wr * 64) * G_LD + seg * DM + u.pn * BM + wc * 32) * 2;
         const unsigned lo = (unsigned)(fr * G_LD + 8 * fq) * 2u;
 #pragma unroll
-        for (int ai = 0; ai < 2; ++ai)
-#pragma unroll
-            for (int m = 0; m < 4; ++m) {
-                u32x4 ga[2], gb[2];
-#pragma unroll
-                for (int bj = 0; bj < 2; ++bj) { const unsigned char* p = gb0 + (size_t)((ai * HALF + m * 16) * G_LD + bj * HALF) * 2; ga[bj] = *(const u32x4*)(p + lo); gb[bj] = *(const u32x4*)(p + DM * 2 + lo); }
-#pragma unroll
-                for (int bj = 0; bj < 2; ++bj) { float a[8], b[8]; unpack8(ga[bj], a); unpack8(gb[bj], b);
+        for (int ai = 0; ai < 2; ++ai) {
+            u32x4 ga[4][2], gb[4][2];
+#pragma unroll
+            for (int m = 0; m < 4; ++m)
+#pragma unroll
+                for (int bj = 0; bj < 2; ++bj) { const unsigned char* p = gb0 + (size_t)((ai * HALF + m * 16) * G_LD + bj * HALF) * 2; ga[m][bj] = *(const u32x4*)(p + lo); gb[m][bj] = *(const u32x4*)(p + DM * 2 + lo); }
+#pragma unroll
+            for (int m = 0; m < 4; ++m)
+#pragma unroll
+                for (int bj = 0; bj < 2; ++bj) { float a[8], b[8]; unpack8(ga[m][bj], a); unpack8(gb[m][bj], b);
 #pragma unroll
                     for (int j = 0; j < 4; ++j) { acc[ai][bj][m][0][j] *= a[j] * __builtin_amdgcn_rcpf(fmaxf(b[j], 1e-30f)); acc[ai][bj][m][1][j] *= a[4 + j] * __builtin_amdgcn_rcpf(fmaxf(b[4 + j], 1e-30f)); } }
-                __builtin_amdgcn_sched_barrier(0);
-            }
+            __builtin_amdgcn_sched_barrier(0);
+        }
     }
     __device__ __forceinline__ void operator()(const f32x4 (&acc)[2][2][4][2], const Unit& u, int wr, int wc, int fr, int fq) const {
         const int row0 = u.pm * BM + wr * 64 + fr, col0 = u.pn * BM + wc * 32 + 8 * fq;
@@ -485,18 +480,17 @@
 __device__ __forceinline__ void stg16(unsigned char* ubase, unsigned off, v4u v) { *(v4u*)(ubase + off) = v; }
 __device__ __forceinline__ void win_map(int drow, int& src, int& nvalid, float& scale) {
     nvalid = 32; scale = 1.f;
-    if (drow < 4096) { src = drow; if (drow < 1024) scale = 0.0625f; }
-    else if (drow < 10240) { src = drow + 16; if (drow >= ZXQ) scale = 0.0625f; }
-    else if (drow == 10240) { src = 4096; nvalid = 16; }
-    else if (drow < 10496) { src = 0; nvalid = 0; }
-    else src = drow - 240;
+    if (drow < 2048) { src = drow; if (drow < 1024) scale = 0.0625f; }
+    else if (drow < NMAIN) { src = drow + 2064; if (drow >= ZXQ && drow < ZS_LD) scale = 0.0625f; }
+    else if (drow < WA_ROW) src = drow - 18432;
+    else { src = 4096; nvalid = 16; }
 }
 __device__ __forceinline__ void ph0_prologue(Frame& F) {
     int tid_ = threadIdx.x; asm volatile("" : "+v"(tid_)); const int tid = tid_, lane = tid & 63; (void)lane;
     LAS float* scr = (LAS float*)(F.lds + F.wave * 16384);
     const int gw = F.vcu * NWAVES + F.wave, NGW = F.G * NWAVES;
     bf16* Wint = (bf16*)(F.ws + WS_RA); bf16* Wbr = (bf16*)(F.ws + WS_WBR); bf16* Wout = (bf16*)(F.ws + WS_WOUT); bf16* Wkv = (bf16*)(F.ws + WS_WKV);
-    constexpr int I_IN = (NIN_T / 32) * 64, I_GLA = 128 * 32, I_CV = 128 * 16, I_XA = 128 * 16, I_OUT = 128 * 64, I_KV = 64 * 64;
+    constexpr int I_IN = 705 * 64, I_GLA = 128 * 32, I_CV = 128 * 16, I_XA = 128 * 16, I_OUT = 128 * 64, I_KV = 64 * 64;
     constexpr int NITEMS = I_IN + I_GLA + I_CV + I_XA + I_OUT + I_KV;
     for (int it = gw; it < NITEMS; it += NGW) {
         int r = it;
@@ -550,19 +544,22 @@
         for (int tt = 0; tt < 16; ++tt) { const LAS float* ar = alr_s + (tg * 16 + tt) * 16; float x = ba;
 #pragma unroll
             for (int r = 0; r < 16; ++r) x += ar[r] * w[r];
-            const float ls = fminf(x, 0.f) - log1pf(__expf(-fabsf(x)));
+            const float ls = fminf(x, 0.f) - __logf(1.f + __expf(-fabsf(x)));
             run += ls * 0.0625f; Bl[tt] = run; }
         tot[tg * 128 + c] = run;
         __syncthreads();
         float off = 0.f, blast = 0.f;
 #pragma unroll
         for (int g = 0; g < 4; ++g) { const float tv = tot[g * 128 + c]; blast += tv; if (g < tg) off += tv; }
-        bf16 kt[16];
-#pragma unroll
-        for (int tt = 0; tt < 16; ++tt) { const float B = Bl[tt] + off; const size_t row = (size_t)ci * 64 + tg * 16 + tt;
-            bf16* qp = zs + row * ZS_LD + ZQ + ch; bf16* kp = zs + row * ZS_LD + ZK + ch;
-            const bf16 kn = f2bf1(bf1(*kp) * __expf(-B)); kt[tt] = kn;
-            *qp = f2bf1(bf1(*qp) * __expf(B)); *kp = kn; }
+        bf16 kt[16], qv[16], kv[16];
+        bf16* qp0 = zs + ((size_t)ci * 64 + tg * 16) * ZS_LD + ZQ + ch; bf16* kp0 = qp0 + (ZK - ZQ);
+#pragma unroll
+        for (int tt = 0; tt < 16; ++tt) { qv[tt] = qp0[(size_t)tt * ZS_LD]; kv[tt] = kp0[(size_t)tt * ZS_LD]; }
+#pragma unroll
+        for (int tt = 0; tt < 16; ++tt) { const float B = Bl[tt] + off;
+            kt[tt] = f2bf1(bf1(kv[tt]) * __expf(-B)); qv[tt] = f2bf1(bf1(qv[tt]) * __expf(B)); }
+#pragma unroll
+        for (int tt = 0; tt < 16; ++tt) { qp0[(size_t)tt * ZS_LD] = qv[tt]; kp0[(size_t)tt * ZS_LD] = kt[tt]; }
         { v4u w0, w1; w0.x = kt[0] | ((unsigned)kt[1] << 16); w0.y = kt[2] | ((unsigned)kt[3] << 16); w0.z = kt[4] | ((unsigned)kt[5] << 16); w0.w = kt[6] | ((unsigned)kt[7] << 16);
           w1.x = kt[8] | ((unsigned)kt[9] << 16); w1.y = kt[10] | ((unsigned)kt[11] << 16); w1.z = kt[12] | ((unsigned)kt[13] << 16); w1.w = kt[14] | ((unsigned)kt[15] << 16);
           bf16* ktp = kinT + (size_t)ch * T + ci * 64 + tg * 16; *(v4u*)ktp = w0; *(v4u*)(ktp + 8) = w1; }
@@ -601,6 +598,22 @@
 }
 typedef short bf16x8 __attribute__((ext_vector_type(8)));
 __device__ __forceinline__ bf16x8 ldfrag(const unsigned char* ubase, unsigned off) { return *(const bf16x8*)(ubase + off); }
+__device__ __forceinline__ void ph1_alr(Frame& F, const bf16* xn, const bf16* WaT) {
+    int tid_ = threadIdx.x; asm volatile("" : "+v"(tid_)); const int lane = tid_ & 63, fr = lane & 15, fq = lane >> 4;
+    const int gw = F.vcu * NWAVES + F.wave, NGW = F.G * NWAVES; float* alr = (float*)(F.ws + WS_ALR);
+    const unsigned xrow = (unsigned)(fr * DM + 8 * fq) * 2u;
+    for (int it = gw; it < T / 16; it += NGW) {
+        const unsigned char* xb = (const unsigned char*)xn + (size_t)it * 16 * DM * 2; const unsigned char* wb = (const unsigned char*)WaT;
+        f32x4 acc = (f32x4){0.f, 0.f, 0.f, 0.f};
+#pragma unroll 1
+        for (int k8 = 0; k8 < 16; ++k8) { bf16x8 fx[8], fw[8];
+#pragma unroll
+            for (int j = 0; j < 8; ++j) { fx[j] = ldfrag(xb + (k8 * 8 + j) * 64, xrow); fw[j] = ldfrag(wb + (k8 * 8 + j) * 64, xrow); }
+#pragma unroll
+            for (int j = 0; j < 8; ++j) acc = __builtin_amdgcn_mfma_f32_16x16x32_bf16(fw[j], fx[j], acc, 0, 0, 0); }
+        *(f32x4*)(alr + (size_t)(it * 16 + fr) * RANK + 4 * fq) = acc;
+    }
+}
 __device__ __forceinline__ void ph_g1(Frame& F) {
     int tid_ = threadIdx.x; asm volatile("" : "+v"(tid_)); const int tid = tid_, lane = tid & 63, fr = lane & 15, fq = lane >> 4, w = F.wave;
     const unsigned lrow = (unsigned)(fr * T + 8 * fq) * 2u;
@@ -694,12 +707,18 @@
         float S[8];
 #pragma unroll
         for (int e = 0; e < 8; ++e) S[e] = 0.f;
-#pragma unroll 4
-        for (int c = 0; c < 128; ++c) { const int ci = seq * 128 + c;
-            v4u* sp = (v4u*)(slot_ptr(F, ci, h) + (size_t)dv * DK + dk8 * 8); float d[8]; unpack8(*sp, d); *sp = pack8(S);
-            const float* ap = Aout + (size_t)ci * GK + h * DK + dk8 * 8; const f32x4 a0 = *(const f32x4*)ap, a1 = *(const f32x4*)(ap + 4);
-            S[0] = a0.x * S[0] + d[0]; S[1] = a0.y * S[1] + d[1]; S[2] = a0.z * S[2] + d[2]; S[3] = a0.w * S[3] + d[3];
-            S[4] = a1.x * S[4] + d[4]; S[5] = a1.y * S[5] + d[5]; S[6] = a1.z * S[6] + d[6]; S[7] = a1.w * S[7] + d[7]; }
+        unsigned char* sb0 = F.ws + (seq ? WS_DS1 : WS_DS0) + ((size_t)h << 18) + ((size_t)dv * DK + dk8 * 8) * 2;
+        const float* ap0 = Aout + (size_t)(seq * 128) * GK + h * DK + dk8 * 8;
+#pragma unroll 1
+        for (int c0 = 0; c0 < 128; c0 += 8) {
+            v4u dd[8]; f32x4 a0[8], a1[8];
+#pragma unroll
+            for (int j = 0; j < 8; ++j) { dd[j] = *(const v4u*)(sb0 + ((size_t)(c0 + j) << 20)); const float* ap = ap0 + (size_t)(c0 + j) * GK; a0[j] = *(const f32x4*)ap; a1[j] = *(const f32x4*)(ap + 4); }
+#pragma unroll
+            for (int j = 0; j < 8; ++j) { float d[8]; unpack8(dd[j], d); *(v4u*)(sb0 + ((size_t)(c0 + j) << 20)) = pack8(S);
+                S[0] = a0[j].x * S[0] + d[0]; S[1] = a0[j].y * S[1] + d[1]; S[2] = a0[j].z * S[2] + d[2]; S[3] = a0[j].w * S[3] + d[3];
+                S[4] = a1[j].x * S[4] + d[4]; S[5] = a1[j].y * S[5] + d[5]; S[6] = a1[j].z * S[6] + d[6]; S[7] = a1[j].w * S[7] + d[7]; }
+        }
         float* op = F.out + O_SGP + ((size_t)((seq * NH + h) * DK + dk8 * 8)) * DV + dv;
 #pragma unroll
         for (int e = 0; e < 8; ++e) op[(size_t)e * DV] = S[e];
@@ -808,20 +827,35 @@
                 v2u ow; ow.x = pk2(o[0], o[1]); ow.y = pk2(o[2], o[3]); *(v2u*)(bb + (size_t)t * DM * 2 + dvl * 2) = ow; } }
     }
 }
+constexpr int CW_CVT_NEXT = 8192, CW_ARRIVE6 = 8256, CW_ARRIVE7 = 8320;
+constexpr int I_GU = (NGU_T / 32) * 64, I_DN = 128 * 172, N_FFN_ITEMS = I_GU + I_DN;
+__device__ __forceinline__ void ffn_item(Frame& F, int r, LAS float* scr, int lane) {
+    bf16* Wgu = (bf16*)(F.ws + WS_RA); bf16* Wdn = (bf16*)(F.ws + WS_WDN);
+    if (r < I_GU) { const int nb = r >> 6, kb = r & 63, drow = nb * 32, tl = drow >> 8, w = drow & 255;
+        const float* W = (w < 128) ? F.in[I_WFG] : F.in[I_WFU]; const int src = tl * 128 + (w & 127);
+        tr_item(W + (size_t)(kb * 64) * DFF + src, DFF, 32, 1.f, Wgu + (size_t)drow * DM + kb * 64, DM, scr, lane); return; }
+    r -= I_GU;
+    { const int nb = r / 172, kb = r % 172;
+        tr_item(F.in[I_WFD] + (size_t)(kb * 64) * DM + nb * 32, DM, 32, 1.f, Wdn + (size_t)(nb * 32) * DFF + kb * 64, DFF, scr, lane); }
+}
+__device__ __forceinline__ void ffn_steal(Frame& F, unsigned* arrive) {
+    int tid_ = threadIdx.x; asm volatile("" : "+v"(tid_)); const int tid = tid_, lane = tid & 63;
+    LAS float* scr = (LAS float*)(F.lds + F.wave * 16384);
+    unsigned* next = (unsigned*)(F.ws + WS_CTL) + CW_CVT_NEXT;
+    if (arrive) { __syncthreads(); if (tid == 0) __hip_atomic_fetch_add(arrive, 1u, __ATOMIC_RELAXED, __HIP_MEMORY_SCOPE_AGENT); }
+    for (;;) {
+        if (arrive && (unsigned)__builtin_amdgcn_readfirstlane(__hip_atomic_load(arrive, __ATOMIC_RELAXED, __HIP_MEMORY_SCOPE_AGENT)) >= (unsigned)F.G) break;
+        unsigned it = 0; if (lane == 0) it = __hip_atomic_fetch_add(next, 1u, __ATOMIC_RELAXED, __HIP_MEMORY_SCOPE_AGENT);
+        it = (unsigned)__builtin_amdgcn_readfirstlane(it);
+        if (it >= (unsigned)N_FFN_ITEMS) break;
+        ffn_item(F, (int)it, scr, lane);
+    }
+}
 __device__ __forceinline__ void ph8_hn_ffnw(Frame& F) {
-    int tid_ = threadIdx.x; asm volatile("" : "+v"(tid_)); const int tid = tid_, lane = tid & 63; (void)lane;
+    int tid_ = threadIdx.x; asm volatile("" : "+v"(tid_)); const int tid = tid_, lane = tid & 63; (void)tid;
     LAS float* scr = (LAS float*)(F.lds + F.wave * 16384);
-    const int gw = F.vcu * NWAVES + F.wave, NGW = F.G * NWAVES;
-    bf16* Wgu = (bf16*)(F.ws + WS_RA); bf16* Wdn = (bf16*)(F.ws + WS_WDN); bf16* hn = (bf16*)(F.ws + WS_HN);
-    constexpr int I_GU = (NGU_T / 32) * 64, I_DN = 128 * 172;
-    for (int it = gw; it < I_GU + I_DN; it += NGW) {
-        int r = it;
-        if (r < I_GU) { const int nb = r >> 6, kb = r & 63, drow = nb * 32, tl = drow >> 8, w = drow & 255;
-            const float* W = (w < 128) ? F.in[I_WFG] : F.in[I_WFU]; const int src = tl * 128 + (w & 127);
-            tr_item(W + (size_t)(kb * 64) * DFF + src, DFF, 32, 1.f, Wgu + (size_t)drow * DM + kb * 64, DM, scr, lane); continue; } r -= I_GU;
-        { const int nb = r / 172, kb = r % 172;
-            tr_item(F.in[I_WFD] + (size_t)(kb * 64) * DM + nb * 32, DM, 32, 1.f, Wdn + (size_t)(nb * 32) * DFF + kb * 64, DFF, scr, lane); }
-    }
+    const int gw = F.vcu * NWAVES + F.wave, NGW = F.G * NWAVES; bf16* hn = (bf16*)(F.ws + WS_HN);
+    for (int it = gw; it < N_FFN_ITEMS; it += NGW) ffn_item(F, it, scr, lane);
     for (int m = gw; m < T; m += NGW) rms_row_to_bf16(F.out + (size_t)m * DM, F.in[I_GFFN], hn + (size_t)m * DM, lane);
 }
 __device__ __forceinline__ void ph11_final(Frame& F) {
@@ -867,10 +901,11 @@
     if (IN(0)) { ph0_prologue(F); } SEAM(0);
 
     if (IN(1)) {
+        const bf16* xn = (const bf16*)((unsigned char*)F.out + OY_XN); const bf16* Wint = (const bf16*)(F.ws + WS_RA);
+        ph1_alr(F, xn, Wint + (size_t)WA_ROW * DM);
         pg8::MultiOrder S; S.init(DM, F.G, (int)blockIdx.x);
-        const bf16* xn = (const bf16*)((unsigned char*)F.out + OY_XN); const bf16* Wint = (const bf16*)(F.ws + WS_RA);
-        S.add(xn, Wint, T, NIN_T); S.add(Wint + (size_t)2048 * DM, xn, GV, T); S.add(F.ws + WS_MEMN, F.ws + WS_WKV, 512, 2048); S.add(F.ws + WS_WKV + (size_t)1024 * DM * 2, F.ws + WS_MEMN, 1024, 512);
-        pg8::EpiZ E{(bf16*)(F.ws + WS_ZS), (float*)(F.ws + WS_ALR), (bf16*)(F.ws + WS_GATES), F.in[I_BMERGE], (bf16*)(F.ws + WS_VT), F.out + O_MKP, F.out + O_MVP, (bf16*)(F.ws + WS_MKV), (bf16*)(F.ws + WS_MVT)};
+        S.add(xn, Wint, T, NMAIN); S.add(Wint + (size_t)WV_ROW * DM, xn, GV, T); S.add(F.ws + WS_MEMN, F.ws + WS_WKV, 512, 2048); S.add(F.ws + WS_WKV + (size_t)1024 * DM * 2, F.ws + WS_MEMN, 1024, 512);
+        pg8::EpiZ E{(bf16*)(F.ws + WS_ZS), (bf16*)(F.ws + WS_GATES), F.in[I_BMERGE], (bf16*)(F.ws + WS_VT), F.out + O_MKP, F.out + O_MVP, (bf16*)(F.ws + WS_MKV), (bf16*)(F.ws + WS_MVT)};
         pg8::gemm_phase<pg8::EpiZ, pg8::MultiOrder, true, true>(F.lds, DM, S, E);
     } SEAM(1);
 
```

New measurement: 9.771 ms. -3.5%, faster.
